# Kernel optimization log

Measured on AMD Instinct MI355X. Metric: run time of the kernel, lower is better.

## Reference

```python
"""Two layers of a hybrid decoder trunk with parallel head groups (Hymba-style).

Each layer: x + W_out[ concat( GatedDeltaNet heads , chunked gMLP spatial-gating groups ) ]
(both reading one RMSNorm'd input through ONE combined input projection), then
x + SwiGLU(RMSNorm(x)); one final RMSNorm at the end.

Input : x (BATCH, SEQ, D_MODEL) float32 plus per-layer stacked parameters.
Output: (BATCH, SEQ, D_MODEL).
"""
import jax, jax.numpy as jnp
from jax import lax
import numpy as np

D_MODEL = 1024
BATCH = 8
SEQ = 2048
DEPTH = 2

MIX_WIDTH = D_MODEL
DN_HEADS = 4
DN_HEAD_K = 128
DN_HEAD_V = 128
DN_K_WIDTH = DN_HEADS * DN_HEAD_K
DN_V_WIDTH = DN_HEADS * DN_HEAD_V
QKV_DIM = 2 * DN_K_WIDTH + DN_V_WIDTH
CONV_WIDTH = 4
DN_CHUNK = 64
GM_GROUPS = 4
GM_GROUP_DIM = 128
GM_WIDTH = GM_GROUPS * GM_GROUP_DIM
GM_CHUNK = 128
D_FF = -(-8 * D_MODEL // (3 * 256)) * 256
EPS = 1e-6

Q_OFF = 0
K_OFF = Q_OFF + DN_K_WIDTH
V_OFF = K_OFF + DN_K_WIDTH
Z_OFF = V_OFF + DN_V_WIDTH
BETA_OFF = Z_OFF + DN_V_WIDTH
A_OFF = BETA_OFF + DN_HEADS
GM_OFF = A_OFF + DN_HEADS
IN_DIM = GM_OFF + 2 * GM_WIDTH


def _rmsnorm(x, g):
    xf = x.astype(jnp.float32)
    y = xf * lax.rsqrt(jnp.mean(xf * xf, axis=-1, keepdims=True) + EPS)
    return (y * g.astype(jnp.float32)).astype(x.dtype)


def _l2norm(x):
    return x * lax.rsqrt(jnp.sum(x * x, axis=-1, keepdims=True) + EPS)


def _causal_depthwise_conv(x, w):
    c = x.shape[-1]
    return lax.conv_general_dilated(
        x, w[:, None, :].astype(x.dtype), window_strides=(1,),
        padding=((CONV_WIDTH - 1, 0),), dimension_numbers=("NWC", "WIO", "NWC"),
        feature_group_count=c)


def _gated_delta_rule(q, k, v, g, beta):
    """Chunked gated delta rule.  S_t = a_t (I - b_t k_t k_t^T) S_{t-1} + b_t k_t v_t^T,
    o_t = S_t^T q_t.  q,k (B,T,H,dk); v (B,T,H,dv); g = log a, beta (B,T,H); all float32."""
    b, t, h, dk = q.shape
    dv = v.shape[-1]
    n = t // DN_CHUNK

    def chunks(a):
        a = jnp.moveaxis(a, 2, 1)
        return a.reshape((b, h, n, DN_CHUNK) + a.shape[3:])

    q, k, v, g, beta = (chunks(a) for a in (q, k, v, g, beta))
    g = jnp.cumsum(g, axis=-1)
    idx = jnp.arange(DN_CHUNK)
    incl = idx[:, None] >= idx[None, :]
    strict = idx[:, None] > idx[None, :]
    diff = g[..., :, None] - g[..., None, :]
    decay = jnp.where(incl, jnp.exp(jnp.where(incl, diff, 0.0)), 0.0)
    k_beta = k * beta[..., None]
    v_beta = v * beta[..., None]
    a_mat = jnp.where(strict, jnp.einsum("bhncd,bhnsd->bhncs", k_beta, k) * decay, 0.0)
    eye = jnp.eye(DN_CHUNK, dtype=a_mat.dtype)
    tri = a_mat + eye
    u = lax.linalg.triangular_solve(tri, v_beta, left_side=True, lower=True)
    w = lax.linalg.triangular_solve(tri, k_beta * jnp.exp(g)[..., None], left_side=True, lower=True)
    qk = jnp.einsum("bhncd,bhnsd->bhncs", q, k) * decay

    def step(s, xs):
        q_c, k_c, u_c, w_c, g_c, qk_c = xs
        v_new = u_c - jnp.einsum("bhcd,bhde->bhce", w_c, s)
        o = (jnp.einsum("bhcd,bhde->bhce", q_c * jnp.exp(g_c)[..., None], s)
             + jnp.einsum("bhcs,bhse->bhce", qk_c, v_new))
        g_last = g_c[..., -1]
        s = (s * jnp.exp(g_last)[..., None, None]
             + jnp.einsum("bhcd,bhce->bhde", k_c * jnp.exp(g_last[..., None] - g_c)[..., None], v_new))
        return s, o

    xs = tuple(jnp.moveaxis(a, 2, 0) for a in (q, k, u, w, g, qk))
    s0 = jnp.zeros((b, h, dk, dv), jnp.float32)
    _, o = lax.scan(step, s0, xs)
    o = jnp.moveaxis(o, 0, 2).reshape(b, h, t, dv)
    return jnp.moveaxis(o, 1, 2)


def _hybrid_mixer(hn, w_in, conv_w, a_log, dt_bias, o_norm_g, ln_v_g, ln_v_b, w_s, b_s, w_out):
    b, t, _ = hn.shape
    proj = hn @ w_in

    qkv = jax.nn.silu(_causal_depthwise_conv(proj[..., Q_OFF:Z_OFF], conv_w)).astype(jnp.float32)
    q = _l2norm(qkv[..., Q_OFF:K_OFF].reshape(b, t, DN_HEADS, DN_HEAD_K)) * (DN_HEAD_K ** -0.5)
    k = _l2norm(qkv[..., K_OFF:V_OFF].reshape(b, t, DN_HEADS, DN_HEAD_K))
    v = qkv[..., V_OFF:Z_OFF].reshape(b, t, DN_HEADS, DN_HEAD_V)
    z = proj[..., Z_OFF:BETA_OFF].astype(jnp.float32).reshape(b, t, DN_HEADS, DN_HEAD_V)
    beta = jax.nn.sigmoid(proj[..., BETA_OFF:A_OFF].astype(jnp.float32))
    g = -jnp.exp(a_log.astype(jnp.float32)) * jax.nn.softplus(
        proj[..., A_OFF:GM_OFF].astype(jnp.float32) + dt_bias.astype(jnp.float32))
    o = _gated_delta_rule(q, k, v, g, beta)
    o = o * lax.rsqrt(jnp.mean(o * o, axis=-1, keepdims=True) + EPS)
    o = o * o_norm_g.astype(jnp.float32) * jax.nn.silu(z)
    o_dn = o.reshape(b, t, DN_V_WIDTH).astype(hn.dtype)

    gm = jax.nn.gelu(proj[..., GM_OFF:IN_DIM])
    u_g = gm[..., :GM_WIDTH]
    v_g = gm[..., GM_WIDTH:].astype(jnp.float32).reshape(b, t, GM_GROUPS, GM_GROUP_DIM)
    mu = jnp.mean(v_g, axis=-1, keepdims=True)
    var = jnp.mean(jnp.square(v_g - mu), axis=-1, keepdims=True)
    v_g = ((v_g - mu) * lax.rsqrt(var + EPS) * ln_v_g.reshape(GM_GROUPS, GM_GROUP_DIM)
           + ln_v_b.reshape(GM_GROUPS, GM_GROUP_DIM)).astype(hn.dtype)
    v_g = v_g.reshape(b, t // GM_CHUNK, GM_CHUNK, GM_GROUPS, GM_GROUP_DIM)
    pos = jnp.arange(GM_CHUNK)
    ws = jnp.where(pos[:, None] >= pos[None, :], w_s, 0.0).astype(hn.dtype)
    sp = jnp.einsum("gts,bnsgc->bntgc", ws, v_g) + b_s.T[:, :, None].astype(hn.dtype)
    o_gm = u_g * sp.reshape(b, t, GM_WIDTH)

    return jnp.concatenate([o_dn, o_gm], axis=-1) @ w_out


def _swiglu(h, w_gate, w_up, w_down):
    return (jax.nn.silu(h @ w_gate) * (h @ w_up)) @ w_down


def setup_inputs(seed: int = 0) -> dict:
    key = jax.random.key(seed)
    ks = jax.random.split(key, 20)
    f32 = jnp.float32
    nrm = lambda k, shape, scale: jax.random.normal(k, shape, f32) * scale
    x = jax.random.normal(ks[0], (BATCH, SEQ, D_MODEL), f32)
    norm_mix = 1.0 + nrm(ks[1], (DEPTH, D_MODEL), 0.02)
    w_in = nrm(ks[2], (DEPTH, D_MODEL, IN_DIM), D_MODEL ** -0.5)
    conv_w = nrm(ks[3], (DEPTH, CONV_WIDTH, QKV_DIM), CONV_WIDTH ** -0.5)
    a_log = jnp.log(jax.random.uniform(ks[4], (DEPTH, DN_HEADS), f32, 1.0, 16.0))
    dt = jnp.exp(jax.random.uniform(ks[5], (DEPTH, DN_HEADS), f32, np.log(1e-3), np.log(1e-1)))
    dt_bias = dt + jnp.log(-jnp.expm1(-dt))
    o_norm_g = 1.0 + nrm(ks[6], (DEPTH, DN_HEAD_V), 0.02)
    ln_v_g = 1.0 + nrm(ks[7], (DEPTH, GM_WIDTH), 0.02)
    ln_v_b = nrm(ks[8], (DEPTH, GM_WIDTH), 0.02)
    w_s = nrm(ks[9], (DEPTH, GM_GROUPS, GM_CHUNK, GM_CHUNK), GM_CHUNK ** -0.5)
    b_s = 1.0 + nrm(ks[10], (DEPTH, GM_GROUPS, GM_CHUNK), 0.02)
    w_out = nrm(ks[11], (DEPTH, MIX_WIDTH, D_MODEL), MIX_WIDTH ** -0.5)
    norm_ffn = 1.0 + nrm(ks[12], (DEPTH, D_MODEL), 0.02)
    w_gate = nrm(ks[13], (DEPTH, D_MODEL, D_FF), D_MODEL ** -0.5)
    w_up = nrm(ks[14], (DEPTH, D_MODEL, D_FF), D_MODEL ** -0.5)
    w_down = nrm(ks[15], (DEPTH, D_FF, D_MODEL), D_FF ** -0.5)
    norm_final = 1.0 + nrm(ks[16], (D_MODEL,), 0.02)
    return {"x": x, "norm_mix": norm_mix, "w_in": w_in, "conv_w": conv_w,
            "a_log": a_log, "dt_bias": dt_bias, "o_norm_g": o_norm_g,
            "ln_v_g": ln_v_g, "ln_v_b": ln_v_b, "w_s": w_s, "b_s": b_s,
            "w_out": w_out, "norm_ffn": norm_ffn, "w_gate": w_gate, "w_up": w_up,
            "w_down": w_down, "norm_final": norm_final}


def reference(x, norm_mix, w_in, conv_w, a_log, dt_bias, o_norm_g, ln_v_g, ln_v_b,
              w_s, b_s, w_out, norm_ffn, w_gate, w_up, w_down, norm_final):
    h = x
    for l in range(DEPTH):
        hn = _rmsnorm(h, norm_mix[l])
        h = h + _hybrid_mixer(hn, w_in[l], conv_w[l], a_log[l], dt_bias[l], o_norm_g[l],
                              ln_v_g[l], ln_v_b[l], w_s[l], b_s[l], w_out[l])
        h = h + _swiglu(_rmsnorm(h, norm_ffn[l]), w_gate[l], w_up[l], w_down[l])
    return _rmsnorm(h, norm_final)
```

## Files before the change

### kernel.hip

```cpp
#include <hip/hip_runtime.h>
#include <cstdio>
#include <cstdint>
namespace pg8 {
#define PG8_LAS __attribute__((address_space(3)))
typedef unsigned short bf16_t;
typedef short bf16x8 __attribute__((ext_vector_type(8)));
typedef float f32x4 __attribute__((ext_vector_type(4)));
typedef unsigned u32x4 __attribute__((ext_vector_type(4)));
constexpr int BM = 256, BK = 64, HALF = 128, HTB = HALF * BK * 2  , STAGE_BYTES = 8 * HTB, NXCD = 8, WGM = 8;

__host__ __device__ __forceinline__ int lds_byte(int r, int c) { const int st = (r >> 4) * 2 + (c >> 5), rr = r & 15, cc = c & 31, ob = rr * 64 + cc * 2; return st * 1024 + (ob ^ (((ob >> 9) & 1) << 5)); }
__host__ __device__ __forceinline__ void stage_rc(int b, int& R, int& C) { const int st = b / 1024, sb = b % 1024, swz = sb ^ (((sb >> 9) & 1) << 5); R = (st >> 1) * 16 + swz / 64; C = (st & 1) * 32 + (swz % 64) / 2; }
__host__ __device__ __forceinline__ int perm32(int rho) { const int n = rho >> 4, i = rho & 15; return 8 * (i >> 2) + 4 * n + (i & 3); }

struct Unit { int pm, pn; };
struct Gemm { const bf16_t* A; const bf16_t* Bt; int M, N, K; };

struct StaticOrder {
    int nM, nN, nwg, G, c;
    __host__ __device__ void init(int M, int N, int G_, int c_) { nM = M / BM; nN = N / BM; nwg = nM * nN; G = G_; c = c_; }
    __host__ __device__ bool next(int i, Unit& u) const {
        const long L = (long)i * G + c; if (L >= nwg) return false;
        int wgid = (int)L; { const int q = nwg / NXCD, r = nwg % NXCD, xcd = wgid % NXCD, off = wgid / NXCD; wgid = (xcd < r ? xcd * (q + 1) : r * (q + 1) + (xcd - r) * q) + off; }
        const int nig = WGM * nN, gid = wgid / nig, fm = gid * WGM, gsz = (nM - fm) < WGM ? (nM - fm) : WGM;
        u.pm = fm + ((wgid % nig) % gsz); u.pn = (wgid % nig) / gsz; return true;
    }
    __device__ __forceinline__ void a_ready(const Unit&) const {}
    __device__ __forceinline__ void done(const Unit&) const {}
};

typedef float f32x2_t __attribute__((ext_vector_type(2))); typedef __bf16 bf16x2_t __attribute__((ext_vector_type(2)));
__device__ __forceinline__ unsigned cvt_pk_bf16(float lo, float hi) { f32x2_t v = {lo, hi}; bf16x2_t b = __builtin_convertvector(v, bf16x2_t); return __builtin_bit_cast(unsigned, b); }
typedef float f32x2 __attribute__((ext_vector_type(2)));
typedef unsigned u32x2 __attribute__((ext_vector_type(2)));
constexpr float RMS_EPS = 1e-6f;
__device__ __forceinline__ float fast_sigmoid(float x) { return __builtin_amdgcn_rcpf(1.0f + __builtin_amdgcn_exp2f(-1.4426950408889634f * x)); }
__device__ __forceinline__ float silu_f(float x) { return x * fast_sigmoid(x); }
__device__ __forceinline__ float gelu_tanh_f(float x) { const float z = 1.5957691216057308f * (x + 0.044715f * x * x * x); return x * fast_sigmoid(z); }
__device__ __forceinline__ float row_rs(const float* ssq, int row) { const f32x4 s = *(const f32x4*)(ssq + (size_t)row * 4); return 1.0f / sqrtf(((s[0] + s[1]) + (s[2] + s[3])) * (1.0f / 1024.0f) + RMS_EPS); }

struct EpiProj {
    static constexpr bool PERM = true, AFTER_DRAIN = false;
    bf16_t* qkv; bf16_t* ocat; bf16_t* vg; const float* ssq;
    __device__ __forceinline__ void operator()(const f32x4 (&acc)[2][2][4][2], const Unit& u, int wr, int wc, int fr, int fq) const {
        const int pn = u.pn; bf16_t* base; int ldc, colt, act;
        if (pn < 6) { base = qkv; ldc = 1536; colt = 256 * pn; act = 0; }
        else if (pn < 8) { base = ocat; ldc = 1024; colt = 256 * (pn - 6); act = 1; }
        else if (pn < 10) { base = ocat; ldc = 1024; colt = 512 + 256 * (pn - 8); act = 2; }
        else { base = vg; ldc = 512; colt = 256 * (pn - 10); act = 2; }
        const int row0 = u.pm * BM + wr * 64 + fr, col0 = colt + wc * 32 + 8 * fq;
#pragma unroll
        for (int ai = 0; ai < 2; ++ai)
#pragma unroll
            for (int m = 0; m < 4; ++m) { const int r = row0 + ai * HALF + m * 16; const float rs = row_rs(ssq, r); bf16_t* rowp = base + (size_t)r * ldc + col0;
#pragma unroll
                for (int bj = 0; bj < 2; ++bj) { f32x4 v0 = acc[ai][bj][m][0] * rs, v1 = acc[ai][bj][m][1] * rs;
                    if (act == 1) {
#pragma unroll
                        for (int e = 0; e < 4; ++e) { v0[e] = silu_f(v0[e]); v1[e] = silu_f(v1[e]); } }
                    else if (act == 2) {
#pragma unroll
                        for (int e = 0; e < 4; ++e) { v0[e] = gelu_tanh_f(v0[e]); v1[e] = gelu_tanh_f(v1[e]); } }
                    u32x4 w; w.x = cvt_pk_bf16(v0[0], v0[1]); w.y = cvt_pk_bf16(v0[2], v0[3]); w.z = cvt_pk_bf16(v1[0], v1[1]); w.w = cvt_pk_bf16(v1[2], v1[3]);
                    *(u32x4*)(rowp + bj * HALF) = w; } }
    }
};

struct EpiSwiglu {
    static constexpr bool PERM = true, AFTER_DRAIN = false;
    bf16_t* hid; const float* ssq;
    __device__ __forceinline__ void operator()(const f32x4 (&acc)[2][2][4][2], const Unit& u, int wr, int wc, int fr, int fq) const {
        const int row0 = u.pm * BM + wr * 64 + fr, col0 = u.pn * HALF + wc * 32 + 8 * fq;
#pragma unroll
        for (int ai = 0; ai < 2; ++ai)
#pragma unroll
            for (int m = 0; m < 4; ++m) { const int r = row0 + ai * HALF + m * 16; const float rs = row_rs(ssq, r);
                f32x4 g0 = acc[ai][0][m][0] * rs, g1 = acc[ai][0][m][1] * rs, u0 = acc[ai][1][m][0] * rs, u1 = acc[ai][1][m][1] * rs;
#pragma unroll
                for (int e = 0; e < 4; ++e) { g0[e] = silu_f(g0[e]) * u0[e]; g1[e] = silu_f(g1[e]) * u1[e]; }
                u32x4 w; w.x = cvt_pk_bf16(g0[0], g0[1]); w.y = cvt_pk_bf16(g0[2], g0[3]); w.z = cvt_pk_bf16(g1[0], g1[1]); w.w = cvt_pk_bf16(g1[2], g1[3]);
                *(u32x4*)(hid + (size_t)r * 2816 + col0) = w; }
    }
};

struct EpiRes {
    static constexpr bool PERM = false, AFTER_DRAIN = true;
    const float* base; float* out; bf16_t* hb; float* ssq;
    __device__ __forceinline__ void fused(f32x4 (&acc)[2][2][4][2], const Unit& u, int wr, int wc, int fr, int fq, PG8_LAS unsigned char* lds, int wid, int lane) const {
        PG8_LAS float* P = (PG8_LAS float*)lds;
        const int col0 = u.pn * BM + wc * 32 + 4 * fq;
#pragma unroll
        for (int ai = 0; ai < 2; ++ai)
#pragma unroll
            for (int m = 0; m < 4; ++m) { const int rl = ai * HALF + wr * 64 + m * 16 + fr; const size_t off = (size_t)(u.pm * BM + rl) * 1024 + col0; float s = 0.f;
#pragma unroll
                for (int bj = 0; bj < 2; ++bj)
#pragma unroll
                    for (int n = 0; n < 2; ++n) { const f32x4 b = *(const f32x4*)(base + off + bj * HALF + n * 16); const f32x4 o = b + acc[ai][bj][m][n];
                        *(f32x4*)(out + off + bj * HALF + n * 16) = o; u32x2 w; w.x = cvt_pk_bf16(o[0], o[1]); w.y = cvt_pk_bf16(o[2], o[3]);
                        *(u32x2*)(hb + off + bj * HALF + n * 16) = w; s += (o[0] * o[0] + o[1] * o[1]) + (o[2] * o[2] + o[3] * o[3]); }
                s += __shfl_xor(s, 16); s += __shfl_xor(s, 32);
                if (fq == 0) P[rl * 4 + wc] = s;
                if (m & 1) asm volatile("" ::: "memory"); }
        asm volatile("s_waitcnt lgkmcnt(0)" ::: "memory"); __builtin_amdgcn_s_barrier(); asm volatile("" ::: "memory");
        const int tid = wid * 64 + lane;
        if (tid < 256) { const float t = (P[tid * 4 + 0] + P[tid * 4 + 1]) + (P[tid * 4 + 2] + P[tid * 4 + 3]); ssq[(size_t)(u.pm * BM + tid) * 4 + u.pn] = t; }
        asm volatile("s_waitcnt lgkmcnt(0)" ::: "memory"); __builtin_amdgcn_s_barrier(); asm volatile("" ::: "memory");
    }
};

template <class Epi, class Sched, bool ALIGN_EPI = false, bool SP2 = false>
__device__ __forceinline__ void gemm_phase(PG8_LAS unsigned char* lds, const Gemm g, const Sched& S, const Epi& E, const int wave_id  ) {
    int tid_ = wave_id * 64 + (int)__builtin_amdgcn_mbcnt_hi(~0u, __builtin_amdgcn_mbcnt_lo(~0u, 0u)); asm volatile("" : "+v"(tid_));
    const int tid = tid_, wid = __builtin_amdgcn_readfirstlane(tid >> 6), lane = tid & 63, wr = wid >> 2, wc = wid & 3, fr = lane & 15, fq = lane >> 4;
    const int K = g.K, nt = K / BK;
    unsigned voffA[2], voffB[2];
#pragma unroll
    for (int i = 0; i < 2; ++i) { int R, C; stage_rc(tid * 16 + i * 8192, R, C); const int Rb = Epi::PERM ? ((R & ~31) + perm32(R & 31)) : R;
        voffA[i] = (unsigned)(R * K + C) * 2u; voffB[i] = (unsigned)(Rb * K + C) * 2u; }
    const size_t kstep = (size_t)(BK * 2);
    const size_t hstep = (size_t)HALF * K * 2;
    const size_t tstep = 2 * hstep;
    const unsigned ldsw = (unsigned)wid * 1024u;
    const int aoff = lds_byte(wr * 64 + fr, fq * 8), boff = lds_byte(wc * 32 + fr, fq * 8);
#define PG8_SA(b, h) (((b) * 2 + (h)) * HTB)
#define PG8_SB(b, h) ((4 + (b) * 2 + (h)) * HTB)
#define PG8_STAGE(bufoff, gbase, voff) do { _Pragma("unroll") for (int _i = 0; _i < 2; ++_i) \
        __builtin_amdgcn_global_load_lds((const unsigned*)((const char*)(gbase) + (voff)[_i]), (PG8_LAS unsigned*)(lds + (bufoff) + ldsw + _i * 8192), 16, 0, 0); } while (0)
#define PG8_LDA(dst, b, h) do { _Pragma("unroll") for (int m = 0; m < 4; ++m) _Pragma("unroll") for (int k = 0; k < 2; ++k) dst[m][k] = *(const PG8_LAS bf16x8*)(lds + PG8_SA(b, h) + aoff + m * 2048 + k * 1024); } while (0)
#define PG8_LDB(dst, b, h) do { _Pragma("unroll") for (int n = 0; n < 2; ++n) _Pragma("unroll") for (int k = 0; k < 2; ++k) dst[n][k] = *(const PG8_LAS bf16x8*)(lds + PG8_SB(b, h) + boff + n * 2048 + k * 1024); } while (0)
#define PG8_MMA(ai, bj, At, Bt) do { __builtin_amdgcn_s_setprio(1); _Pragma("unroll") for (int m = 0; m < 4; ++m) _Pragma("unroll") for (int n = 0; n < 2; ++n) _Pragma("unroll") for (int k = 0; k < 2; ++k) \
        acc[ai][bj][m][n] = __builtin_amdgcn_mfma_f32_16x16x32_bf16(Bt[n][k], At[m][k], acc[ai][bj][m][n], 0, 0, 0); __builtin_amdgcn_s_setprio(0); } while (0)
#define PG8_WAIT_V(n) asm volatile("s_waitcnt vmcnt(" #n ")" ::: "memory")
#define PG8_WAIT_L(n) asm volatile("s_waitcnt lgkmcnt(" #n ")" ::: "memory")
#define PG8_BAR __builtin_amdgcn_s_barrier()
#define PG8_SCHED __builtin_amdgcn_sched_barrier(0)
    Unit cur, nxt; int ui = 0;
    if (!S.next(0, cur)) return;
    f32x4 acc[2][2][4][2];
#pragma unroll
    for (int a = 0; a < 2; ++a)
#pragma unroll
        for (int b = 0; b < 2; ++b)
#pragma unroll
            for (int m = 0; m < 4; ++m)
#pragma unroll
                for (int n = 0; n < 2; ++n) acc[a][b][m][n] = (f32x4){0.f, 0.f, 0.f, 0.f};
    bf16x8 At[4][2], B0[2][2], B1[2][2];
    const char* cA = (const char*)g.A + (size_t)cur.pm * tstep; const char* cB = (const char*)g.Bt + (size_t)cur.pn * tstep;
    S.a_ready(cur);
    if constexpr (SP2) {
        PG8_STAGE(PG8_SB(0, 0), cB, voffB); PG8_STAGE(PG8_SB(0, 1), cB + hstep, voffB); PG8_STAGE(PG8_SA(0, 0), cA, voffA); PG8_STAGE(PG8_SA(0, 1), cA + hstep, voffA);
        if (wr == 1) PG8_BAR;
        PG8_WAIT_V(2); PG8_BAR;
        PG8_STAGE(PG8_SB(1, 0), cB + kstep, voffB); PG8_STAGE(PG8_SA(1, 0), cA + kstep, voffA); PG8_STAGE(PG8_SB(1, 1), cB + hstep + kstep, voffB);
        PG8_WAIT_V(6); PG8_BAR;
    } else {
        PG8_STAGE(PG8_SB(0, 0), cB, voffB); PG8_STAGE(PG8_SA(0, 0), cA, voffA); PG8_STAGE(PG8_SB(0, 1), cB + hstep, voffB); PG8_STAGE(PG8_SA(0, 1), cA + hstep, voffA);
        if (wr == 1) PG8_BAR;
        PG8_WAIT_V(4); PG8_BAR;
        PG8_STAGE(PG8_SB(1, 0), cB + kstep, voffB); PG8_STAGE(PG8_SA(1, 0), cA + kstep, voffA); PG8_STAGE(PG8_SB(1, 1), cB + hstep + kstep, voffB);
        PG8_WAIT_V(6); PG8_BAR;
    }
    for (;;) {
        const bool has_next = S.next(ui + 1, nxt);
        const char* nA = has_next ? (const char*)g.A + (size_t)nxt.pm * tstep : cA; const char* nB = has_next ? (const char*)g.Bt + (size_t)nxt.pn * tstep : cB;
        for (int t = 0; t < nt; t += 2) {
            const bool last = (t == nt - 2);
            const char* a1 = cA + (size_t)(t + 1) * kstep;
            const char* a2 = last ? nA : cA + (size_t)(t + 2) * kstep; const char* b2 = last ? nB : cB + (size_t)(t + 2) * kstep;
            const char* a3 = a2 + kstep; const char* b3 = b2 + kstep;
            if (last && has_next) S.a_ready(nxt);
            if constexpr (SP2) {
            PG8_LDB(B0, 0, 0); PG8_LDB(B1, 0, 1); PG8_SCHED; PG8_LDA(At, 0, 0); PG8_STAGE(PG8_SA(1, 1), a1 + hstep, voffA);
            PG8_WAIT_V(8); PG8_WAIT_L(0); PG8_BAR; PG8_MMA(0, 0, At, B0); PG8_MMA(0, 1, At, B1); PG8_BAR; PG8_SCHED;
            PG8_LDA(At, 0, 1); PG8_STAGE(PG8_SB(0, 0), b2, voffB); PG8_STAGE(PG8_SB(0, 1), b2 + hstep, voffB); PG8_STAGE(PG8_SA(0, 0), a2, voffA);
            PG8_WAIT_V(8); PG8_WAIT_L(0); PG8_BAR; PG8_MMA(1, 0, At, B0); PG8_MMA(1, 1, At, B1); PG8_BAR; PG8_SCHED;
            PG8_LDB(B0, 1, 0); PG8_LDB(B1, 1, 1); PG8_SCHED; PG8_LDA(At, 1, 0); PG8_STAGE(PG8_SA(0, 1), a2 + hstep, voffA);
            PG8_WAIT_V(8); PG8_WAIT_L(0); PG8_BAR; PG8_MMA(0, 0, At, B0); PG8_MMA(0, 1, At, B1); PG8_BAR; PG8_SCHED;
            PG8_LDA(At, 1, 1); PG8_STAGE(PG8_SB(1, 0), b3, voffB); PG8_STAGE(PG8_SB(1, 1), b3 + hstep, voffB); PG8_STAGE(PG8_SA(1, 0), a3, voffA);
            PG8_WAIT_V(8); PG8_WAIT_L(0); PG8_BAR; PG8_MMA(1, 0, At, B0); PG8_MMA(1, 1, At, B1); PG8_BAR; PG8_SCHED;
            } else {
            PG8_LDB(B0, 0, 0); PG8_SCHED; PG8_LDA(At, 0, 0); PG8_STAGE(PG8_SA(1, 1), a1 + hstep, voffA);
            PG8_WAIT_L(8); PG8_BAR; PG8_WAIT_L(0); PG8_MMA(0, 0, At, B0); PG8_BAR; PG8_SCHED;
            PG8_LDB(B1, 0, 1); PG8_STAGE(PG8_SB(0, 0), b2, voffB);
            PG8_BAR; PG8_WAIT_L(0); PG8_MMA(0, 1, At, B1); PG8_BAR;
            PG8_LDA(At, 0, 1); PG8_STAGE(PG8_SA(0, 0), a2, voffA);
            PG8_BAR; PG8_WAIT_L(0); PG8_MMA(1, 0, At, B0); PG8_BAR; PG8_SCHED;
            PG8_STAGE(PG8_SB(0, 1), b2 + hstep, voffB);
            PG8_WAIT_V(6); PG8_BAR; PG8_MMA(1, 1, At, B1); PG8_BAR;
            PG8_LDB(B0, 1, 0); PG8_SCHED; PG8_LDA(At, 1, 0); PG8_STAGE(PG8_SA(0, 1), a2 + hstep, voffA);
            PG8_WAIT_L(8); PG8_BAR; PG8_WAIT_L(0); PG8_MMA(0, 0, At, B0); PG8_BAR; PG8_SCHED;
            PG8_LDB(B1, 1, 1); PG8_STAGE(PG8_SB(1, 0), b3, voffB);
            PG8_BAR; PG8_WAIT_L(0); PG8_MMA(0, 1, At, B1); PG8_BAR;
            PG8_LDA(At, 1, 1); PG8_STAGE(PG8_SA(1, 0), a3, voffA);
            PG8_BAR; PG8_WAIT_L(0); PG8_MMA(1, 0, At, B0); PG8_BAR; PG8_SCHED;
            PG8_STAGE(PG8_SB(1, 1), b3 + hstep, voffB);
            PG8_WAIT_V(6); PG8_BAR; PG8_MMA(1, 1, At, B1); PG8_BAR;
            }
        }
        if constexpr (ALIGN_EPI) { if (wr == 0) PG8_BAR; }
        if constexpr (!Epi::AFTER_DRAIN) { E(acc, cur, wr, wc, fr, fq); S.done(cur); }
        if (!has_next) break;
#pragma unroll
        for (int a = 0; a < 2; ++a)
#pragma unroll
            for (int b = 0; b < 2; ++b)
#pragma unroll
                for (int m = 0; m < 4; ++m)
#pragma unroll
                    for (int n = 0; n < 2; ++n) acc[a][b][m][n] = (f32x4){0.f, 0.f, 0.f, 0.f};
        cur = nxt; cA = nA; cB = nB; ++ui;
        if constexpr (ALIGN_EPI) { if (wr == 1) PG8_BAR; }
    }
    PG8_WAIT_V(0);
    if constexpr (!ALIGN_EPI) { if (wr == 0) PG8_BAR; }
    PG8_BAR;
    if constexpr (Epi::AFTER_DRAIN) { E.fused(acc, cur, wr, wc, fr, fq, lds, wid, lane); S.done(cur); }
#undef PG8_SA
#undef PG8_SB
#undef PG8_STAGE
#undef PG8_LDA
#undef PG8_LDB
#undef PG8_MMA
#undef PG8_WAIT_V
#undef PG8_WAIT_L
#undef PG8_BAR
#undef PG8_SCHED
}
}

constexpr int NWAVES = 8;
#ifndef MK_N_LAUNCHES
#define MK_N_LAUNCHES 1
#endif
constexpr int N_PHASES = 12;
constexpr int BATCH = 8, T = 2048, D = 1024, M = BATCH * T, DEPTH = 2;
constexpr int NPROJ = 3072, IN_DIM = 3080, QKV = 1536, DFF = 2816, NGU = 2 * DFF;
constexpr int NH = 4, DK = 128, CH = 64, NCH = T / CH;
constexpr int GMC = 128;
constexpr size_t WS_CTL = 0, CTL_BYTES = 1u << 20;
constexpr size_t SZ_WIN = (size_t)NPROJ * D * 2, SZ_WBA = 16 * D * 2, SZ_WOUT = (size_t)D * D * 2, SZ_WGU = (size_t)NGU * D * 2, SZ_WDN = (size_t)D * DFF * 2, SZ_WSB = 4 * 128 * 128 * 2;
constexpr size_t SZ_WL = SZ_WIN + SZ_WBA + SZ_WOUT + SZ_WGU + SZ_WDN + SZ_WSB;
constexpr size_t WS_W = WS_CTL + CTL_BYTES;
constexpr size_t OFF_WIN = 0, OFF_WBA = OFF_WIN + SZ_WIN, OFF_WOUT = OFF_WBA + SZ_WBA, OFF_WGU = OFF_WOUT + SZ_WOUT, OFF_WDN = OFF_WGU + SZ_WGU, OFF_WSB = OFF_WDN + SZ_WDN;
constexpr size_t WS_BG = WS_W + DEPTH * SZ_WL;
constexpr size_t WS_SSQ = WS_BG + (size_t)M * 8 * 4;
constexpr size_t WS_HB = WS_SSQ + (size_t)M * 4 * 4;
constexpr size_t WS_R = WS_HB + (size_t)M * D * 2;
constexpr size_t WS_QKV = WS_R;
constexpr size_t WS_OCAT = WS_QKV + (size_t)M * QKV * 2;
constexpr size_t WS_VG = WS_OCAT + (size_t)M * D * 2;
constexpr size_t WS_RING = WS_VG + (size_t)M * 512 * 2;
constexpr size_t WS_HID = WS_R;
constexpr int SL_WN = 0, SL_QG = 16384, SL_KGT = 32768, SL_QK = 49152, SL_UT = 57344, SL_MISC = 73728, SLOT_BYTES = 73984;
constexpr size_t WS_SSAVE = WS_RING + (size_t)32 * NCH * SLOT_BYTES;
constexpr size_t WS_END = WS_SSAVE + (size_t)32 * 512 * 128;
static_assert((size_t)M * DFF * 2 <= WS_RING - WS_R, "hidden overlay fits");
static_assert(WS_END <= 268435456ull, "d_ws map fits 256 MiB");
constexpr int CW_BAR = 4096;
constexpr int CW_FLAG = 16384;
static_assert((CW_FLAG + 2 * 32 * 32 * 16) * 4 <= (int)CTL_BYTES, "ctl words");
constexpr int RING_BYTES = 131072, MISC_OFF = RING_BYTES + 320, LDS_BYTES = 147456;

#define GAS __attribute__((address_space(1)))
#define LAS __attribute__((address_space(3)))
typedef unsigned short bf16;
typedef unsigned v4u __attribute__((ext_vector_type(4)));
typedef unsigned v2u __attribute__((ext_vector_type(2)));
typedef float f32x4 __attribute__((ext_vector_type(4)));
typedef float f32x2 __attribute__((ext_vector_type(2)));
typedef short bf16x8 __attribute__((ext_vector_type(8)));
typedef short bf16x4 __attribute__((ext_vector_type(4)));
typedef GAS unsigned gu32;
#define RLX_AGENT __ATOMIC_RELAXED, __HIP_MEMORY_SCOPE_AGENT
#define LDS_WAIT() asm volatile("s_waitcnt lgkmcnt(0)" ::: "memory")
#define VM_WAIT() asm volatile("s_waitcnt vmcnt(0)" ::: "memory")
__device__ __forceinline__ unsigned pk2(float lo, float hi) { return pg8::cvt_pk_bf16(lo, hi); }
__device__ __forceinline__ float bf_lo(unsigned u) { return __uint_as_float(u << 16); }
__device__ __forceinline__ float bf_hi(unsigned u) { return __uint_as_float(u & 0xffff0000u); }
__device__ __forceinline__ float bf2f(unsigned short s) { return __uint_as_float((unsigned)s << 16); }
__device__ __forceinline__ float wave_sum(float v) {
#pragma unroll
    for (int o = 1; o < 64; o <<= 1) v += __shfl_xor(v, o);
    return v;
}
__device__ __forceinline__ bf16x8 mk8(v2u a, v2u b) { v4u t; t.x = a.x; t.y = a.y; t.z = b.x; t.w = b.y; return __builtin_bit_cast(bf16x8, t); }
__device__ __forceinline__ v2u pk4(f32x4 v) { v2u r; r.x = pk2(v[0], v[1]); r.y = pk2(v[2], v[3]); return r; }
__device__ __forceinline__ v2u pk4n(f32x4 v) { v2u r; r.x = pk2(-v[0], -v[1]); r.y = pk2(-v[2], -v[3]); return r; }
#define MFMA16(a, b, c) __builtin_amdgcn_mfma_f32_16x16x32_bf16((a), (b), (c), 0, 0, 0)
__device__ __forceinline__ void st16_wt(__amdgpu_buffer_rsrc_t r, unsigned off, v4u v) { __builtin_amdgcn_raw_buffer_store_b128(v, r, (int)off, 0, 16); }

#define XB_TMO      128
#define XB_XCNT(j)  (256  + 64 * (j))
#define XB_XSUB(j)  (1280 + 64 * (j))
#define XB_XGEN(j)  (2304 + 64 * (j))
#define XB_TOP      3328
#define XB_TOPGEN   3392
#define XCD_BAR_WORDS 3456
#define XB_SPIN_CAP (1u << 18)
__device__ __forceinline__ unsigned xb_ld(unsigned* p)              { return __hip_atomic_load(p, __ATOMIC_RELAXED, __HIP_MEMORY_SCOPE_AGENT); }
__device__ __forceinline__ unsigned xb_add(unsigned* p, unsigned v) { return __hip_atomic_fetch_add(p, v, __ATOMIC_RELAXED, __HIP_MEMORY_SCOPE_AGENT); }
__device__ __forceinline__ unsigned xb_xcc_id() { return (unsigned)__builtin_amdgcn_s_getreg((3 << 11) | 20) & 0xFu; }
#define XB_SPIN(cond, bar) do { unsigned _sp = 0; while (cond) { __builtin_amdgcn_s_sleep(1); \
    if ((++_sp & 255u) == 0u) { if (xb_ld(&(bar)[XB_TMO])) break; if (_sp > XB_SPIN_CAP) { atomicAdd(&(bar)[XB_TMO], 1u); break; } } } } while (0)
struct XcdBarrier { unsigned* bar; unsigned x; volatile LAS unsigned* st; };
__device__ __forceinline__ XcdBarrier xcd_barrier_post(unsigned* bar, volatile LAS unsigned* st) {
    XcdBarrier b; b.bar = bar; b.x = xb_xcc_id(); b.st = st;
    if (threadIdx.x == 0) (void)xb_add(&bar[XB_XCNT(b.x)], 1u);
    return b;
}
__device__ __forceinline__ void xcd_barrier_complete(unsigned* bar, unsigned x, unsigned& nloc, unsigned& nx) {
    const unsigned G = gridDim.x * gridDim.y * gridDim.z;
    unsigned sum, cnt, mine, sp = 0u;
    for (;;) {
        sum = 0u; cnt = 0u; mine = 0u;
#pragma unroll
        for (unsigned j = 0; j < 16; ++j) { const unsigned c = xb_ld(&bar[XB_XCNT(j)]); sum += c; cnt += (c > 0u) ? 1u : 0u; mine = (j == x) ? c : mine; }
        if (sum == G) break;
        __builtin_amdgcn_s_sleep(1);
        if ((++sp & 255u) == 0u) { if (xb_ld(&bar[XB_TMO])) break; if (sp > XB_SPIN_CAP) { atomicAdd(&bar[XB_TMO], 1u); break; } }
    }
    nloc = mine > 0u ? mine : 1u; nx = cnt > 0u ? cnt : 1u;
}
__device__ __forceinline__ void xcd_barrier(const XcdBarrier& b, const int wave_id) {
    asm volatile("s_waitcnt vmcnt(0)" ::: "memory");
    __syncthreads();
    if (wave_id == 0 && __builtin_amdgcn_mbcnt_hi(~0u, __builtin_amdgcn_mbcnt_lo(~0u, 0u)) == 0u) {
        unsigned* bar = b.bar;
        __builtin_amdgcn_s_waitcnt(0);
        unsigned nloc = b.st[0], nx = b.st[1];
        if (nloc == 0u) { xcd_barrier_complete(bar, b.x, nloc, nx); b.st[0] = nloc; b.st[1] = nx; }
        const unsigned old = xb_add(&bar[XB_XSUB(b.x)], 1u);
        const unsigned gen = old / nloc;
        if (old + 1u == (gen + 1u) * nloc) {
            __builtin_amdgcn_fence(__ATOMIC_RELEASE, "agent");
            asm volatile("s_waitcnt vmcnt(0)" ::: "memory");
            const unsigned og = xb_add(&bar[XB_TOP], 1u);
            const unsigned tg = og / nx;
            if (og + 1u == (tg + 1u) * nx) xb_add(&bar[XB_TOPGEN], 1u);
            else XB_SPIN(xb_ld(&bar[XB_TOPGEN]) == tg, bar);
            __builtin_amdgcn_fence(__ATOMIC_ACQUIRE, "agent");
            xb_add(&bar[XB_XGEN(b.x)], 1u);
            asm volatile("s_waitcnt vmcnt(0)" ::: "memory");
        } else {
            XB_SPIN(xb_ld(&bar[XB_XGEN(b.x)]) == gen, bar);
            __builtin_amdgcn_fence(__ATOMIC_ACQUIRE, "agent");
            asm volatile("s_waitcnt vmcnt(0)" ::: "memory");
        }
    }
    __syncthreads();
}

struct Args { const float* in[17]; float* out; unsigned char* ws; int ph_lo, ph_hi; };
#define CAS __attribute__((address_space(4)))
struct Frame {
    LAS unsigned char* lds;
    int tid, lane, wave, G, vcu;
    const CAS Args* A;
};
struct LayerW { bf16 *win, *wba, *wout, *wgu, *wdn, *wsb; };
__device__ __forceinline__ LayerW layer_w(unsigned char* ws, int l) {
    unsigned char* b = ws + WS_W + (size_t)l * SZ_WL; LayerW w;
    w.win = (bf16*)(b + OFF_WIN); w.wba = (bf16*)(b + OFF_WBA); w.wout = (bf16*)(b + OFF_WOUT); w.wgu = (bf16*)(b + OFF_WGU); w.wdn = (bf16*)(b + OFF_WDN); w.wsb = (bf16*)(b + OFF_WSB);
    return w;
}

__device__ __forceinline__ void p0_transpose_item(const float* W, int K, int N, int k0, int nsrc0, bf16* WT, int drow0, const float* scale, LAS float* scr, int lane) {
#pragma unroll 8
    for (int i = 0; i < 32; ++i) { const int kk = 2 * i + (lane >> 5); float v = W[(size_t)(k0 + kk) * N + nsrc0 + (lane & 31)]; if (scale) v *= scale[k0 + kk]; scr[kk * 33 + (lane & 31)] = v; }
    LDS_WAIT(); asm volatile("" ::: "memory");
    const int c = lane & 7;
#pragma unroll
    for (int j = 0; j < 4; ++j) { const int n = (lane >> 3) + 8 * j; const LAS float* s = scr + (8 * c) * 33 + n;
        v4u o; o.x = pk2(s[0 * 33], s[1 * 33]); o.y = pk2(s[2 * 33], s[3 * 33]); o.z = pk2(s[4 * 33], s[5 * 33]); o.w = pk2(s[6 * 33], s[7 * 33]);
        *(GAS v4u*)(WT + (size_t)(drow0 + n) * K + k0 + 8 * c) = o; }
    LDS_WAIT(); asm volatile("" ::: "memory");
}
__device__ __forceinline__ void p0_prologue(Frame& F) {
    LAS float* scr = (LAS float*)(F.lds + F.wave * 16384);
    const int gw = F.vcu * NWAVES + F.wave, NGW = F.G * NWAVES;
    constexpr int I_IN = (D / 64) * (NPROJ / 32), I_OUT = (D / 64) * (D / 32), I_GU = (D / 64) * (NGU / 32), I_DN = (DFF / 64) * (D / 32), I_L = I_IN + I_OUT + I_GU + I_DN;
    for (int it = gw; it < DEPTH * I_L; it += NGW) {
        const int l = it / I_L; int r = it % I_L; const LayerW w = layer_w(F.A->ws, l);
        if (r < I_IN) { const int nb = r % (NPROJ / 32), kb = r / (NPROJ / 32); const int nd = nb * 32, ns = nd + (nd >= 2048 ? 8 : 0);
            p0_transpose_item(F.A->in[2] + (size_t)l * D * IN_DIM, D, IN_DIM, kb * 64, ns, w.win, nd, F.A->in[1] + l * D, scr, F.lane); continue; } r -= I_IN;
        if (r < I_OUT) { const int nb = r % (D / 32), kb = r / (D / 32);
            p0_transpose_item(F.A->in[11] + (size_t)l * D * D, D, D, kb * 64, nb * 32, w.wout, nb * 32, nullptr, scr, F.lane); continue; } r -= I_OUT;
        if (r < I_GU) { const int nb = r % (NGU / 32), kb = r / (NGU / 32); const int tile = nb >> 3, j = nb & 7;
            const float* src = (j < 4 ? F.A->in[13] : F.A->in[14]) + (size_t)l * D * DFF;
            p0_transpose_item(src, D, DFF, kb * 64, tile * 128 + (j & 3) * 32, w.wgu, nb * 32, F.A->in[12] + l * D, scr, F.lane); continue; } r -= I_GU;
        { const int nb = r % (D / 32), kb = r / (D / 32);
            p0_transpose_item(F.A->in[15] + (size_t)l * DFF * D, DFF, D, kb * 64, nb * 32, w.wdn, nb * 32, nullptr, scr, F.lane); }
    }
    const int gt = F.vcu * (NWAVES * 64) + F.tid, NGT = F.G * NWAVES * 64;
    for (int i = gt; i < DEPTH * 16 * D; i += NGT) { const int l = i / (16 * D), j = (i / D) & 15, k = i % D;
        const float v = j < 8 ? F.A->in[2][(size_t)l * D * IN_DIM + (size_t)k * IN_DIM + 2048 + j] * F.A->in[1][l * D + k] : 0.f;
        layer_w(F.A->ws, l).wba[j * D + k] = (bf16)(pk2(v, 0.f) & 0xffffu); }
    for (int i = gt; i < DEPTH * 4 * 128 * 128; i += NGT) { const int l = i / (4 * 128 * 128), e = i % (4 * 128 * 128), t = (e >> 7) & 127, s = e & 127;
        const float v = (t >= s) ? F.A->in[9][i] : 0.f; layer_w(F.A->ws, l).wsb[e] = (bf16)(pk2(v, 0.f) & 0xffffu); }
    bf16* hb = (bf16*)(F.A->ws + WS_HB); float* ssq = (float*)(F.A->ws + WS_SSQ);
    for (int m = gw; m < M; m += NGW) {
        const GAS f32x4* xr = (const GAS f32x4*)(F.A->in[0] + (size_t)m * D) + F.lane; f32x4 v[4]; float s = 0.f;
#pragma unroll
        for (int j = 0; j < 4; ++j) { v[j] = xr[64 * j]; s += (v[j].x * v[j].x + v[j].y * v[j].y) + (v[j].z * v[j].z + v[j].w * v[j].w); }
        s = wave_sum(s);
        GAS v2u* o8 = (GAS v2u*)(hb + (size_t)m * D) + F.lane;
#pragma unroll
        for (int j = 0; j < 4; ++j) { v2u o; o.x = pk2(v[j].x, v[j].y); o.y = pk2(v[j].z, v[j].w); o8[64 * j] = o; }
        if (F.lane == 0) *(GAS f32x4*)(ssq + (size_t)m * 4) = (f32x4){s, 0.f, 0.f, 0.f};
    }
}

__device__ __forceinline__ void ba_rows(Frame& F, int l, int row0) {
    const bf16* hb = (const bf16*)(F.A->ws + WS_HB); const bf16* wba = layer_w(F.A->ws, l).wba; const float* ssq = (const float*)(F.A->ws + WS_SSQ); float* bg = (float*)(F.A->ws + WS_BG);
    const int fr = F.lane & 15, fq = F.lane >> 4, w = F.wave;
    f32x4 acc[4];
#pragma unroll
    for (int m = 0; m < 4; ++m) acc[m] = (f32x4){0.f, 0.f, 0.f, 0.f};
#pragma unroll
    for (int ks = 0; ks < 4; ++ks) { const int k0 = 128 * w + 32 * ks + 8 * fq;
        const bf16x8 b = *(const GAS bf16x8*)(wba + (size_t)fr * D + k0);
#pragma unroll
        for (int m = 0; m < 4; ++m) { const bf16x8 a = *(const GAS bf16x8*)(hb + (size_t)(row0 + 16 * m + fr) * D + k0); acc[m] = MFMA16(a, b, acc[m]); } }
    LAS float* part = (LAS float*)F.lds;
#pragma unroll
    for (int m = 0; m < 4; ++m)
#pragma unroll
        for (int r = 0; r < 4; ++r) part[(w * 64 + 16 * m + 4 * fq + r) * 16 + fr] = acc[m][r];
    LDS_WAIT(); __syncthreads();
    { const int row = F.tid >> 3, j = F.tid & 7; float s = 0.f;
#pragma unroll
      for (int ww = 0; ww < 8; ++ww) s += part[(ww * 64 + row) * 16 + j];
      s *= pg8::row_rs(ssq, row0 + row);
      float o;
      if (j < 4) o = 1.0f / (1.0f + __expf(-s));
      else { const float z = s + F.A->in[5][l * 4 + (j - 4)]; const float sp = z > 20.f ? z : log1pf(__expf(z)); o = -__expf(F.A->in[4][l * 4 + (j - 4)]) * sp; }
      bg[(size_t)(row0 + row) * 8 + j] = o; }
    __syncthreads();
}

constexpr int PK_KB = 0, PK_QB = 17408, PK_VT = 34816, PK_KT = 69632, PK_AF = 104448, PK_TD = 121856, PK_GC = 124928, PK_QKT = 132096;
constexpr int SC_W = 0, SC_Q = 17408, SC_K = 34816, SC_QK = 53248, SC_O = 62464;

__device__ __forceinline__ void delta_prep_item(Frame& F, int l, int b, int h, int n, unsigned char* slot, gu32* flag) {
    const __amdgpu_buffer_rsrc_t srs = __builtin_amdgcn_make_buffer_rsrc(slot, 0, SLOT_BYTES, 0x00020000);
    const bf16* qkv = (const bf16*)(F.A->ws + WS_QKV); const float* bg = (const float*)(F.A->ws + WS_BG); const float* convw = F.A->in[3] + (size_t)l * 4 * QKV;
    LAS unsigned char* L = F.lds; int lane_ = F.lane; asm volatile("" : "+v"(lane_));
    const int lane = lane_, w = F.wave, tid = w * 64 + lane, fr = lane & 15, fq = lane >> 4;
    const int t0 = n * CH, R0 = b * T + t0;
    float gc, bval;
    { const float gv = bg[(size_t)(R0 + lane) * 8 + 4 + h]; bval = bg[(size_t)(R0 + lane) * 8 + h]; gc = gv;
#pragma unroll
      for (int o = 1; o < 64; o <<= 1) { const float t = __shfl_up(gc, o); if (lane >= o) gc += t; } }
    const float glast = __shfl(gc, 63);
    if (w == 0) { ((LAS float*)(L + PK_GC))[lane] = gc; ((LAS float*)(L + PK_GC))[64 + lane] = bval; }
    float eg[8], ek[8], be[8];
#pragma unroll
    for (int i = 0; i < 8; ++i) { const float g_i = __shfl(gc, 8 * w + i); eg[i] = __expf(g_i); ek[i] = __expf(glast - g_i); be[i] = __shfl(bval, 8 * w + i); }
#ifndef SK_A
    const int ch = 2 * lane;
#pragma unroll 1
    for (int X = 0; X < 3; ++X) { const int XX = (X == 0) ? 1 : (X == 1 ? 0 : 2);
        const int colx = XX * 512 + h * 128 + ch;
        float cw0[4], cw1[4];
#pragma unroll
        for (int j = 0; j < 4; ++j) { const f32x2 c2 = *(const GAS f32x2*)(convw + (size_t)j * QKV + colx); cw0[j] = c2.x; cw1[j] = c2.y; }
        float x0[11], x1[11];
#pragma unroll
        for (int rr = 0; rr < 11; ++rr) { const int tt = t0 + 8 * w + rr - 3; unsigned u = 0u; if (tt >= 0) u = *(const GAS unsigned*)(qkv + (size_t)(R0 + 8 * w + rr - 3) * QKV + colx); x0[rr] = bf_lo(u); x1[rr] = bf_hi(u); }
        float y0[8], y1[8];
#pragma unroll
        for (int i = 0; i < 8; ++i) { float a0 = 0.f, a1 = 0.f;
#pragma unroll
            for (int j = 0; j < 4; ++j) { a0 += cw0[j] * x0[i + j]; a1 += cw1[j] * x1[i + j]; }
            y0[i] = pg8::silu_f(a0); y1[i] = pg8::silu_f(a1); }
        if (XX < 2) {
#pragma unroll
            for (int i = 0; i < 8; ++i) { const float sq = wave_sum(y0[i] * y0[i] + y1[i] * y1[i]); const float rn = (XX == 0 ? 0.08838834764831845f : 1.0f) / sqrtf(sq + 1e-6f); y0[i] *= rn; y1[i] *= rn; } }
        if (XX == 0) {
#pragma unroll
            for (int i = 0; i < 8; ++i) { const int c = 8 * w + i;
                *(LAS unsigned*)(L + PK_QB + c * 272 + ch * 2) = pk2(y0[i], y1[i]); }
        } else if (XX == 1) {
#pragma unroll
            for (int i = 0; i < 8; ++i) { const int c = 8 * w + i; *(LAS unsigned*)(L + PK_KB + c * 272 + ch * 2) = pk2(y0[i], y1[i]); }
            { v4u kg; kg.x = pk2(y0[0] * ek[0], y0[1] * ek[1]); kg.y = pk2(y0[2] * ek[2], y0[3] * ek[3]); kg.z = pk2(y0[4] * ek[4], y0[5] * ek[5]); kg.w = pk2(y0[6] * ek[6], y0[7] * ek[7]);
              st16_wt(srs, SL_KGT + ((ch) * 64 + 8 * w) * 2, kg);
              kg.x = pk2(y1[0] * ek[0], y1[1] * ek[1]); kg.y = pk2(y1[2] * ek[2], y1[3] * ek[3]); kg.z = pk2(y1[4] * ek[4], y1[5] * ek[5]); kg.w = pk2(y1[6] * ek[6], y1[7] * ek[7]);
              st16_wt(srs, SL_KGT + ((ch + 1) * 64 + 8 * w) * 2, kg); }
            LAS float* kt = (LAS float*)(L + PK_KT + ch * 272 + 8 * w * 4);
            *(LAS f32x4*)kt = (f32x4){y0[0] * be[0] * eg[0], y0[1] * be[1] * eg[1], y0[2] * be[2] * eg[2], y0[3] * be[3] * eg[3]};
            *(LAS f32x4*)(kt + 4) = (f32x4){y0[4] * be[4] * eg[4], y0[5] * be[5] * eg[5], y0[6] * be[6] * eg[6], y0[7] * be[7] * eg[7]};
            *(LAS f32x4*)(kt + 68) = (f32x4){y1[0] * be[0] * eg[0], y1[1] * be[1] * eg[1], y1[2] * be[2] * eg[2], y1[3] * be[3] * eg[3]};
            *(LAS f32x4*)(kt + 72) = (f32x4){y1[4] * be[4] * eg[4], y1[5] * be[5] * eg[5], y1[6] * be[6] * eg[6], y1[7] * be[7] * eg[7]};
        } else {
            LAS float* vt = (LAS float*)(L + PK_VT + ch * 272 + 8 * w * 4);
            *(LAS f32x4*)vt = (f32x4){y0[0] * be[0], y0[1] * be[1], y0[2] * be[2], y0[3] * be[3]};
            *(LAS f32x4*)(vt + 4) = (f32x4){y0[4] * be[4], y0[5] * be[5], y0[6] * be[6], y0[7] * be[7]};
            *(LAS f32x4*)(vt + 68) = (f32x4){y1[0] * be[0], y1[1] * be[1], y1[2] * be[2], y1[3] * be[3]};
            *(LAS f32x4*)(vt + 72) = (f32x4){y1[4] * be[4], y1[5] * be[5], y1[6] * be[6], y1[7] * be[7]};
        }
        asm volatile("" ::: "memory");
    }
#endif
    if (tid == 0) st16_wt(srs, SL_MISC, (v4u){__float_as_uint(__expf(glast)), 0u, 0u, 0u});
    LDS_WAIT(); __syncthreads();
    const LAS float* GC = (const LAS float*)(L + PK_GC); const LAS float* BE = GC + 64;
#ifndef SK_B1
    for (int fi = w; fi < 10; fi += 8) { const int mb = fi >= 6 ? 3 : (fi >= 3 ? 2 : (fi >= 1 ? 1 : 0)), sb = fi - (mb * (mb + 1)) / 2;
        f32x4 acc = (f32x4){0.f, 0.f, 0.f, 0.f};
#pragma unroll
        for (int ks = 0; ks < 4; ++ks) { const bf16x8 a = *(const LAS bf16x8*)(L + PK_KB + (16 * mb + fr) * 272 + (32 * ks + 8 * fq) * 2); const bf16x8 bb = *(const LAS bf16x8*)(L + PK_KB + (16 * sb + fr) * 272 + (32 * ks + 8 * fq) * 2); acc = MFMA16(a, bb, acc); }
        const int s = 16 * sb + fr; const float gs = GC[s];
#pragma unroll
        for (int r = 0; r < 4; ++r) { const int c = 16 * mb + 4 * fq + r; const float v = (c > s) ? acc[r] * BE[c] * __expf(fminf(GC[c] - gs, 0.f)) : 0.f; ((LAS float*)(L + PK_AF))[c * 68 + s] = v; } }
#endif
    LDS_WAIT(); __syncthreads();
#ifndef SK_C
    if (w < 4) { const int cc = fr; float t[16];
#pragma unroll
        for (int j = 0; j < 16; ++j) t[j] = (j == cc) ? 1.f : 0.f;
#pragma unroll
        for (int r = 1; r < 16; ++r) { const LAS f32x4* arow = (const LAS f32x4*)((const LAS float*)(L + PK_AF) + (16 * w + r) * 68 + 16 * w); float a = t[r];
            f32x4 av[4];
#pragma unroll
            for (int j4 = 0; j4 < 4; ++j4) if (4 * j4 < r) av[j4] = arow[j4];
#pragma unroll
            for (int j = 0; j < r; ++j) a -= av[j >> 2][j & 3] * t[j];
            t[r] = a; asm volatile("" ::: "memory"); }
        if (lane < 16) {
#pragma unroll
            for (int r = 0; r < 16; ++r) *(LAS unsigned short*)(L + PK_TD + (16 * w + r) * 48 + cc * 2) = (unsigned short)(pk2(r == cc ? 0.f : t[r], 0.f) & 0xffffu); }
    } else { const int mb = w - 4; const int c = 16 * mb + fr; const float gcc = GC[c];
#pragma unroll 1
        for (int sb = 0; sb < 4; ++sb) { v2u o; o.x = 0u; o.y = 0u;
            if (sb <= mb) { f32x4 acc = (f32x4){0.f, 0.f, 0.f, 0.f};
#pragma unroll
                for (int ks = 0; ks < 4; ++ks) { const bf16x8 kf = *(const LAS bf16x8*)(L + PK_KB + (16 * sb + fr) * 272 + (32 * ks + 8 * fq) * 2); const bf16x8 qf = *(const LAS bf16x8*)(L + PK_QB + (16 * mb + fr) * 272 + (32 * ks + 8 * fq) * 2); acc = MFMA16(kf, qf, acc); }
                f32x4 v;
#pragma unroll
                for (int r = 0; r < 4; ++r) { const int s = 16 * sb + 4 * fq + r; v[r] = (c >= s) ? acc[r] * __expf(fminf(gcc - GC[s], 0.f)) : 0.f; }
                o = pk4(v); }
            *(LAS v2u*)(L + PK_QKT + c * 144 + (16 * sb + 4 * fq) * 2) = o; } }
#endif
    LDS_WAIT(); __syncthreads();
#ifndef SK_D
    {
        const LAS float* AF = (const LAS float*)(L + PK_AF);
        const v2u z2 = (v2u){0u, 0u};
        bf16x8 td[4];
#pragma unroll
        for (int bb = 0; bb < 4; ++bb) td[bb] = mk8(*(const LAS v2u*)(L + PK_TD + (16 * bb + fr) * 48 + 4 * fq * 2), z2);
        const bf16x8 a10 = mk8(pk4n(*(const LAS f32x4*)(AF + (16 + fr) * 68 + 4 * fq)), z2);
        const bf16x8 a2x = mk8(pk4n(*(const LAS f32x4*)(AF + (32 + fr) * 68 + 4 * fq)), pk4n(*(const LAS f32x4*)(AF + (32 + fr) * 68 + 16 + 4 * fq)));
        const bf16x8 a3a = mk8(pk4n(*(const LAS f32x4*)(AF + (48 + fr) * 68 + 4 * fq)), pk4n(*(const LAS f32x4*)(AF + (48 + fr) * 68 + 16 + 4 * fq)));
        const bf16x8 a3b = mk8(pk4n(*(const LAS f32x4*)(AF + (48 + fr) * 68 + 32 + 4 * fq)), z2);
#pragma unroll
        for (int f = 0; f < 2; ++f) { const int n0 = 32 * w + 16 * f; const bool isU = n0 < 128; const int col = (n0 & 127) + fr;
            const LAS float* img = (const LAS float*)(L + (isU ? PK_VT : PK_KT) + col * 272);
            f32x4 X0 = *(const LAS f32x4*)(img + 4 * fq), X1 = *(const LAS f32x4*)(img + 16 + 4 * fq), X2 = *(const LAS f32x4*)(img + 32 + 4 * fq), X3 = *(const LAS f32x4*)(img + 48 + 4 * fq);
            X0 = MFMA16(td[0], mk8(pk4(X0), z2), X0);
            X1 = MFMA16(a10, mk8(pk4(X0), z2), X1); X1 = MFMA16(td[1], mk8(pk4(X1), z2), X1);
            const bf16x8 x01 = mk8(pk4(X0), pk4(X1));
            X2 = MFMA16(a2x, x01, X2); X2 = MFMA16(td[2], mk8(pk4(X2), z2), X2);
            X3 = MFMA16(a3a, x01, X3); X3 = MFMA16(a3b, mk8(pk4(X2), z2), X3); X3 = MFMA16(td[3], mk8(pk4(X3), z2), X3);
            if (isU) { LAS unsigned char* up = L + PK_VT + col * 272 + 4 * fq * 2;
                *(LAS v2u*)(up) = pk4(X0); *(LAS v2u*)(up + 32) = pk4(X1); *(LAS v2u*)(up + 64) = pk4(X2); *(LAS v2u*)(up + 96) = pk4(X3); }
            else { LAS unsigned char* wp = L + PK_KB + (4 * fq) * 272 + col * 2;
#pragma unroll
                for (int r = 0; r < 4; ++r) { *(LAS unsigned short*)(wp + (r) * 272) = (unsigned short)(pk2(-X0[r], 0.f) & 0xffffu); *(LAS unsigned short*)(wp + (16 + r) * 272) = (unsigned short)(pk2(-X1[r], 0.f) & 0xffffu);
                    *(LAS unsigned short*)(wp + (32 + r) * 272) = (unsigned short)(pk2(-X2[r], 0.f) & 0xffffu); *(LAS unsigned short*)(wp + (48 + r) * 272) = (unsigned short)(pk2(-X3[r], 0.f) & 0xffffu); } }
        }
    }
#endif
    LDS_WAIT(); __syncthreads();
#pragma unroll
    for (int i = 0; i < 2; ++i) { const int idx = tid + 512 * i, row = idx >> 4, c16 = idx & 15;
        st16_wt(srs, SL_WN + row * 256 + c16 * 16, *(const LAS v4u*)(L + PK_KB + row * 272 + c16 * 16));
        const v4u q = *(const LAS v4u*)(L + PK_QB + row * 272 + c16 * 16); const float e = __expf(GC[row]);
        st16_wt(srs, SL_QG + row * 256 + c16 * 16, (v4u){pk2(bf_lo(q.x) * e, bf_hi(q.x) * e), pk2(bf_lo(q.y) * e, bf_hi(q.y) * e), pk2(bf_lo(q.z) * e, bf_hi(q.z) * e), pk2(bf_lo(q.w) * e, bf_hi(q.w) * e)}); }
#pragma unroll
    for (int i = 0; i < 2; ++i) { const int idx = tid + 512 * i, row = idx >> 3, c16 = idx & 7; st16_wt(srs, SL_UT + row * 128 + c16 * 16, *(const LAS v4u*)(L + PK_VT + row * 272 + c16 * 16)); }
    { const int row = tid >> 3, c16 = tid & 7; st16_wt(srs, SL_QK + row * 128 + c16 * 16, *(const LAS v4u*)(L + PK_QKT + row * 144 + c16 * 16)); }
    asm volatile("s_waitcnt vmcnt(0)" ::: "memory");
    __syncthreads();
    if (tid == 0) __hip_atomic_store(flag, 1u, RLX_AGENT);
}

__device__ __forceinline__ void scan_wait(gu32* flag, gu32* tmo) {
    unsigned sp = 0;
    while ((unsigned)__builtin_amdgcn_readfirstlane(__hip_atomic_load(flag, RLX_AGENT)) == 0u) {
        __builtin_amdgcn_s_sleep(2);
        if ((++sp & 1023u) == 0u) { if (__hip_atomic_load(tmo, RLX_AGENT) != 0u) break; if (sp > (1u << 22)) { __hip_atomic_store(tmo, 1u, RLX_AGENT); break; } } }
    __builtin_amdgcn_fence(__ATOMIC_ACQUIRE, "agent");
    asm volatile("s_waitcnt vmcnt(0)" ::: "memory");
}
struct ScanPre { v4u w[2], q[2], k[2], qk, z0, z1; v2u u[4]; float dl; };
__device__ __forceinline__ void scan_load(ScanPre& P, const unsigned char* slot, const bf16* zrow, int tid, int w, int fr, int fq) {
#pragma unroll
    for (int i = 0; i < 2; ++i) { const int idx = tid + 512 * i;
        P.w[i] = *(const GAS v4u*)(slot + SL_WN + idx * 16); P.q[i] = *(const GAS v4u*)(slot + SL_QG + idx * 16); P.k[i] = *(const GAS v4u*)(slot + SL_KGT + idx * 16); }
    P.qk = *(const GAS v4u*)(slot + SL_QK + tid * 16);
#pragma unroll
    for (int m = 0; m < 4; ++m) P.u[m] = *(const GAS v2u*)(slot + SL_UT + ((16 * w + fr) * 64 + 16 * m + 4 * fq) * 2);
    P.dl = *(const GAS float*)(slot + SL_MISC);
    P.z0 = *(const GAS v4u*)zrow; P.z1 = *(const GAS v4u*)(zrow + 8);
}
__device__ __forceinline__ void delta_scan(Frame& F, int l, int bh) {
    const int b = bh >> 2, h = bh & 3; LAS unsigned char* L = F.lds; const int w = F.wave;
    bf16* ocat = (bf16*)(F.A->ws + WS_OCAT); const float* ong = F.A->in[6] + l * 128;
    gu32* flags = (gu32*)(F.A->ws + WS_CTL) + CW_FLAG + (size_t)((l * 32 + bh) * 32) * 16; gu32* tmo = (gu32*)(F.A->ws + WS_CTL) + CW_BAR + XB_TMO;
    const unsigned char* slot0 = F.A->ws + WS_RING + (size_t)(bh * NCH) * SLOT_BYTES;
    f32x4 S[8];
#pragma unroll
    for (int f = 0; f < 8; ++f) S[f] = (f32x4){0.f, 0.f, 0.f, 0.f};
    ScanPre P;
    { int lane_ = F.lane; asm volatile("" : "+v"(lane_)); const int lane = lane_, tid = w * 64 + lane, fr = lane & 15, fq = lane >> 4;
      if (w == 0) scan_wait(flags, tmo);
      __syncthreads();
      scan_load(P, slot0, ocat + (size_t)(b * T + (tid >> 3)) * D + h * 128 + 16 * (tid & 7), tid, w, fr, fq); }
#pragma unroll 1
    for (int n = 0; n < NCH; ++n) {
        int lane_ = F.lane; asm volatile("" : "+v"(lane_)); const int lane = lane_, tid = w * 64 + lane, fr = lane & 15, fq = lane >> 4;
#pragma unroll
        for (int i = 0; i < 2; ++i) { const int idx = tid + 512 * i;
            *(LAS v4u*)(L + SC_W + (idx >> 4) * 272 + (idx & 15) * 16) = P.w[i]; *(LAS v4u*)(L + SC_Q + (idx >> 4) * 272 + (idx & 15) * 16) = P.q[i];
            *(LAS v4u*)(L + SC_K + (idx >> 3) * 144 + (idx & 7) * 16) = P.k[i]; }
        *(LAS v4u*)(L + SC_QK + (tid >> 3) * 144 + (tid & 7) * 16) = P.qk;
        f32x4 vn[4], o[4];
#pragma unroll
        for (int m = 0; m < 4; ++m) { vn[m] = (f32x4){bf_lo(P.u[m].x), bf_hi(P.u[m].x), bf_lo(P.u[m].y), bf_hi(P.u[m].y)}; o[m] = (f32x4){0.f, 0.f, 0.f, 0.f}; }
        const float dl = P.dl; const v4u zc0 = P.z0, zc1 = P.z1;
        if (n + 1 < NCH && w == 0) scan_wait(flags + (n + 1) * 16, tmo);
        LDS_WAIT(); __syncthreads();
        if (n + 1 < NCH) scan_load(P, slot0 + (size_t)(n + 1) * SLOT_BYTES, ocat + (size_t)(b * T + (n + 1) * CH + (tid >> 3)) * D + h * 128 + 16 * (tid & 7), tid, w, fr, fq);
        bf16x8 Sb[4];
#pragma unroll
        for (int ks = 0; ks < 4; ++ks) Sb[ks] = mk8(pk4(S[2 * ks]), pk4(S[2 * ks + 1]));
#pragma unroll
        for (int m = 0; m < 4; ++m)
#pragma unroll
            for (int ks = 0; ks < 4; ++ks) { const LAS unsigned char* p = L + (16 * m + fr) * 272 + (32 * ks + 4 * fq) * 2;
                vn[m] = MFMA16(mk8(*(const LAS v2u*)(p + SC_W), *(const LAS v2u*)(p + SC_W + 32)), Sb[ks], vn[m]);
                o[m] = MFMA16(mk8(*(const LAS v2u*)(p + SC_Q), *(const LAS v2u*)(p + SC_Q + 32)), Sb[ks], o[m]); }
        bf16x8 Vb[2];
#pragma unroll
        for (int kc = 0; kc < 2; ++kc) Vb[kc] = mk8(pk4(vn[2 * kc]), pk4(vn[2 * kc + 1]));
#pragma unroll
        for (int m = 0; m < 4; ++m)
#pragma unroll
            for (int kc = 0; kc < 2; ++kc) { const LAS unsigned char* p = L + SC_QK + (16 * m + fr) * 144 + (32 * kc + 4 * fq) * 2; o[m] = MFMA16(mk8(*(const LAS v2u*)p, *(const LAS v2u*)(p + 32)), Vb[kc], o[m]); }
#pragma unroll
        for (int f = 0; f < 8; ++f) { S[f] = S[f] * dl;
#pragma unroll
            for (int kc = 0; kc < 2; ++kc) { const LAS unsigned char* p = L + SC_K + (16 * f + fr) * 144 + (32 * kc + 4 * fq) * 2; S[f] = MFMA16(mk8(*(const LAS v2u*)p, *(const LAS v2u*)(p + 32)), Vb[kc], S[f]); } }
#pragma unroll
        for (int m = 0; m < 4; ++m)
#pragma unroll
            for (int r = 0; r < 4; ++r) ((LAS float*)(L + SC_O))[(16 * m + 4 * fq + r) * 132 + 16 * w + fr] = o[m][r];
        LDS_WAIT(); __syncthreads();
        {
            const int row = tid >> 3, seg = tid & 7; const LAS float* orow = (const LAS float*)(L + SC_O) + row * 132 + 16 * seg;
            f32x4 v[4]; float s = 0.f;
#pragma unroll
            for (int j = 0; j < 4; ++j) { v[j] = *(const LAS f32x4*)(orow + 4 * j); s += (v[j].x * v[j].x + v[j].y * v[j].y) + (v[j].z * v[j].z + v[j].w * v[j].w); }
            s += __shfl_xor(s, 1); s += __shfl_xor(s, 2); s += __shfl_xor(s, 4);
            const float rs = 1.0f / sqrtf(s * (1.0f / 128.0f) + 1e-6f);
            bf16* zp = ocat + (size_t)(b * T + n * CH + row) * D + h * 128 + 16 * seg;
            const unsigned zz[8] = {zc0.x, zc0.y, zc0.z, zc0.w, zc1.x, zc1.y, zc1.z, zc1.w}; unsigned oo[8];
#pragma unroll
            for (int j = 0; j < 8; ++j) { const int e = 16 * seg + 2 * j; const float a = v[j >> 1][(2 * j) & 3] * rs * ong[e] * bf_lo(zz[j]); const float c = v[j >> 1][(2 * j + 1) & 3] * rs * ong[e + 1] * bf_hi(zz[j]); oo[j] = pk2(a, c); }
            *(GAS v4u*)zp = (v4u){oo[0], oo[1], oo[2], oo[3]}; *(GAS v4u*)(zp + 8) = (v4u){oo[4], oo[5], oo[6], oo[7]};
        }
    }
    __syncthreads();
}

__device__ __forceinline__ void gmlp_item(Frame& F, int l, int item) {
    const int g = item & 3, n = (item >> 2) & 15, b = item >> 6; const int R0 = b * T + n * GMC;
    const bf16* vg = (const bf16*)(F.A->ws + WS_VG); bf16* ocat = (bf16*)(F.A->ws + WS_OCAT); const bf16* wsb = layer_w(F.A->ws, l).wsb + (size_t)g * 128 * 128;
    const float* lng = F.A->in[7] + l * 512 + g * 128; const float* lnb = F.A->in[8] + l * 512 + g * 128; const float* bs = F.A->in[10] + (size_t)l * 512 + g * 128;
    LAS unsigned char* L = F.lds; int lane_ = F.lane; asm volatile("" : "+v"(lane_)); const int lane = lane_, w = F.wave, fr = lane & 15, fq = lane >> 4;
    { const int ch = 2 * lane; const float g0 = lng[ch], g1 = lng[ch + 1], b0 = lnb[ch], b1 = lnb[ch + 1]; float y0[16], y1[16];
#pragma unroll
      for (int i = 0; i < 16; ++i) { const unsigned u = *(const GAS unsigned*)(vg + (size_t)(R0 + 16 * w + i) * 512 + g * 128 + ch); const float a0 = bf_lo(u), a1 = bf_hi(u);
          const float mu = wave_sum(a0 + a1) * (1.0f / 128.0f); const float d0 = a0 - mu, d1 = a1 - mu; const float var = wave_sum(d0 * d0 + d1 * d1) * (1.0f / 128.0f); const float rs = 1.0f / sqrtf(var + 1e-6f);
          y0[i] = d0 * rs * g0 + b0; y1[i] = d1 * rs * g1 + b1; }
      *(LAS v4u*)(L + ch * 272 + 32 * w) = (v4u){pk2(y0[0], y0[1]), pk2(y0[2], y0[3]), pk2(y0[4], y0[5]), pk2(y0[6], y0[7])};
      *(LAS v4u*)(L + ch * 272 + 32 * w + 16) = (v4u){pk2(y0[8], y0[9]), pk2(y0[10], y0[11]), pk2(y0[12], y0[13]), pk2(y0[14], y0[15])};
      *(LAS v4u*)(L + (ch + 1) * 272 + 32 * w) = (v4u){pk2(y1[0], y1[1]), pk2(y1[2], y1[3]), pk2(y1[4], y1[5]), pk2(y1[6], y1[7])};
      *(LAS v4u*)(L + (ch + 1) * 272 + 32 * w + 16) = (v4u){pk2(y1[8], y1[9]), pk2(y1[10], y1[11]), pk2(y1[12], y1[13]), pk2(y1[14], y1[15])}; }
    LDS_WAIT(); __syncthreads();
    const int t = 16 * w + fr; const int nks = (16 * w + 15) / 32 + 1;
    bf16x8 wf[4];
#pragma unroll
    for (int ks = 0; ks < 4; ++ks) wf[ks] = (ks < nks) ? *(const GAS bf16x8*)(wsb + (size_t)t * 128 + 32 * ks + 8 * fq) : (bf16x8){0, 0, 0, 0, 0, 0, 0, 0};
    const float bst = bs[t];
#pragma unroll
    for (int nf = 0; nf < 8; ++nf) { f32x4 acc = (f32x4){0.f, 0.f, 0.f, 0.f};
#pragma unroll
        for (int ks = 0; ks < 4; ++ks) if (ks < nks) { const bf16x8 vf = *(const LAS bf16x8*)(L + (16 * nf + fr) * 272 + (32 * ks + 8 * fq) * 2); acc = MFMA16(vf, wf[ks], acc); }
        bf16* up = ocat + (size_t)(R0 + t) * D + 512 + g * 128 + 16 * nf + 4 * fq; const v2u u = *(const GAS v2u*)up;
        v2u o; o.x = pk2(bf_lo(u.x) * (acc[0] + bst), bf_hi(u.x) * (acc[1] + bst)); o.y = pk2(bf_lo(u.y) * (acc[2] + bst), bf_hi(u.y) * (acc[3] + bst));
        *(GAS v2u*)up = o; }
    __syncthreads();
}

__device__ __forceinline__ void final_norm(Frame& F) {
    const int gw = F.vcu * NWAVES + F.wave, NGW = F.G * NWAVES; const float* ssq = (const float*)(F.A->ws + WS_SSQ); const float* gn = F.A->in[16];
    f32x4 gv[4];
#pragma unroll
    for (int j = 0; j < 4; ++j) gv[j] = *(const GAS f32x4*)(gn + 4 * F.lane + 256 * j);
    for (int m = gw; m < M; m += NGW) { const float rs = pg8::row_rs(ssq, m); GAS f32x4* xr = (GAS f32x4*)(F.A->out + (size_t)m * D) + F.lane;
#pragma unroll
        for (int j = 0; j < 4; ++j) { f32x4 v = xr[64 * j]; v = v * rs * gv[j]; xr[64 * j] = v; } }
}

__global__ void __launch_bounds__(NWAVES * 64, 2) hyb_fwd(Args args) {
    extern __shared__ __attribute__((aligned(16))) unsigned char lds[];
    Frame F;
    F.lds = (LAS unsigned char*)lds;
    F.tid = threadIdx.x; F.lane = F.tid & 63; F.wave = __builtin_amdgcn_readfirstlane(F.tid >> 6);
    const int wave0 = F.wave;
    F.G = gridDim.x; { const int bx = blockIdx.x; F.vcu = (F.G % 8 == 0) ? (bx % 8) * (F.G / 8) + bx / 8 : bx; }
    F.A = (const CAS Args*)__builtin_amdgcn_kernarg_segment_ptr();
    gu32* ctl = (gu32*)(args.ws + WS_CTL);
    volatile LAS unsigned* MISC = (volatile LAS unsigned*)(F.lds + MISC_OFF);
    for (int u = F.tid; u < 1024 / 4; u += NWAVES * 64) ((LAS unsigned*)(F.lds + RING_BYTES))[u] = 0u;
    __syncthreads();
    const int lo = args.ph_lo, hi = args.ph_hi;
    const bool multi = (hi - lo) > 1;
    XcdBarrier bar; bar.bar = (unsigned*)(ctl + CW_BAR); bar.x = 0; bar.st = nullptr;
    if (multi) bar = xcd_barrier_post((unsigned*)(ctl + CW_BAR), MISC + 8);
#define RELAUNDER() do { int t_ = wave0 * 64 + (int)__builtin_amdgcn_mbcnt_hi(~0u, __builtin_amdgcn_mbcnt_lo(~0u, 0u)); asm volatile("" : "+v"(t_)); F.tid = t_; F.lane = t_ & 63; F.wave = wave0; const CAS Args* a_ = (const CAS Args*)__builtin_amdgcn_kernarg_segment_ptr(); asm volatile("" : "+s"(a_)); F.A = a_; } while (0)
#define IN(k) (lo <= (k) && (k) < hi)
#define SEAM(k) do { if (IN(k) && IN((k) + 1)) xcd_barrier(bar, wave0); } while (0)
#define WSP(off) (F.A->ws + (off))
#ifndef NO_P0
    if (IN(0)) { RELAUNDER(); p0_prologue(F); }
#endif
    SEAM(0);
#pragma unroll 1
    for (int l = 0; l < DEPTH; ++l) { const int pb = 1 + 5 * l;
        if (IN(pb)) {
            RELAUNDER();
#ifndef NO_G1
            { pg8::Gemm g{(bf16*)WSP(WS_HB), layer_w(F.A->ws, l).win, M, NPROJ, D}; pg8::StaticOrder S; S.init(M, NPROJ, F.G, (int)blockIdx.x);
              pg8::EpiProj E{(bf16*)WSP(WS_QKV), (bf16*)WSP(WS_OCAT), (bf16*)WSP(WS_VG), (const float*)WSP(WS_SSQ)};
              pg8::gemm_phase<pg8::EpiProj, pg8::StaticOrder, true, true>(F.lds, g, S, E, wave0); }
#endif
#ifndef NO_BA
            RELAUNDER();
            for (int r0 = 64 * (int)blockIdx.x; r0 < M; r0 += 64 * F.G) ba_rows(F, l, r0);
#endif
        } SEAM(pb);
        if (IN(pb + 1)) {
            RELAUNDER();
            if ((int)blockIdx.x < 32) {
#ifndef NO_DELTA
                delta_scan(F, l, (int)blockIdx.x);
#endif
            } else { const int p = (int)blockIdx.x - 32, np = F.G - 32;
#ifndef NO_DELTA
#pragma unroll 1
                for (int j = p; j < 32 * NCH; j += np) { const int bh = j & 31, n = j >> 5;
                    delta_prep_item(F, l, bh >> 2, bh & 3, n, F.A->ws + WS_RING + (size_t)(bh * NCH + n) * SLOT_BYTES, (gu32*)(F.A->ws + WS_CTL) + CW_FLAG + (size_t)((l * 32 + bh) * 32 + n) * 16); }
#endif
#ifndef NO_GMLP
#pragma unroll 1
                for (int it = p; it < 512; it += np) gmlp_item(F, l, it);
#endif
            }
        } SEAM(pb + 1);
        if (IN(pb + 2)) {
            RELAUNDER();
#ifndef NO_G2
            pg8::Gemm g{(bf16*)WSP(WS_OCAT), layer_w(F.A->ws, l).wout, M, D, D}; pg8::StaticOrder S; S.init(M, D, F.G, (int)blockIdx.x);
            pg8::EpiRes E{l == 0 ? F.A->in[0] : F.A->out, F.A->out, (bf16*)WSP(WS_HB), (float*)WSP(WS_SSQ)};
            pg8::gemm_phase<pg8::EpiRes, pg8::StaticOrder, false, true>(F.lds, g, S, E, wave0);
#endif
        } SEAM(pb + 2);
        if (IN(pb + 3)) {
            RELAUNDER();
#ifndef NO_G3
            pg8::Gemm g{(bf16*)WSP(WS_HB), layer_w(F.A->ws, l).wgu, M, NGU, D}; pg8::StaticOrder S; S.init(M, NGU, F.G, (int)blockIdx.x);
            pg8::EpiSwiglu E{(bf16*)WSP(WS_HID), (const float*)WSP(WS_SSQ)};
            pg8::gemm_phase<pg8::EpiSwiglu, pg8::StaticOrder, true, true>(F.lds, g, S, E, wave0);
#endif
        } SEAM(pb + 3);
        if (IN(pb + 4)) {
            RELAUNDER();
#ifndef NO_G4
            pg8::Gemm g{(bf16*)WSP(WS_HID), layer_w(F.A->ws, l).wdn, M, D, DFF}; pg8::StaticOrder S; S.init(M, D, F.G, (int)blockIdx.x);
            pg8::EpiRes E{F.A->out, F.A->out, (bf16*)WSP(WS_HB), (float*)WSP(WS_SSQ)};
            pg8::gemm_phase<pg8::EpiRes, pg8::StaticOrder, false, true>(F.lds, g, S, E, wave0);
#endif
        } SEAM(pb + 4);
    }
#ifndef NO_FN
    if (IN(11)) { RELAUNDER(); final_norm(F); }
#endif
#undef IN
#undef SEAM
}

extern "C" void kernel_launch(void* const* d_in, const int* in_sizes, int n_in, void* d_out, int out_size, void* d_ws, size_t ws_size, hipStream_t stream) {
    static int grid = 0;
    if (grid == 0) {
        if (n_in != 17 || in_sizes[0] != M * D || out_size != M * D || ws_size < WS_END) { fprintf(stderr, "kernel_launch: unexpected shapes (n_in %d, in0 %d, out %d, ws %zu < %zu)\n", n_in, n_in > 0 ? in_sizes[0] : -1, out_size, ws_size, (size_t)WS_END); grid = -1; return; }
        int dev = 0, cus = 0, per_cu = 0;
        if (hipGetDevice(&dev) != hipSuccess || hipDeviceGetAttribute(&cus, hipDeviceAttributeMultiprocessorCount, dev) != hipSuccess) { grid = -1; return; }
        if (hipFuncSetAttribute((const void*)hyb_fwd, hipFuncAttributeMaxDynamicSharedMemorySize, LDS_BYTES) != hipSuccess) { fprintf(stderr, "kernel_launch: hipFuncSetAttribute failed\n"); grid = -1; return; }
        if (hipOccupancyMaxActiveBlocksPerMultiprocessor(&per_cu, (const void*)hyb_fwd, NWAVES * 64, LDS_BYTES) != hipSuccess || per_cu < 1) { fprintf(stderr, "kernel_launch: occupancy query says %d blocks per CU\n", per_cu); per_cu = 1; }
        (void)hipGetLastError();
        grid = cus;
    }
    if (grid < 0) return;
    (void)hipMemsetAsync((char*)d_ws + WS_CTL, 0, CTL_BYTES, stream);
    Args a{};
    for (int i = 0; i < 17; ++i) a.in[i] = (const float*)d_in[i];
    a.out = (float*)d_out; a.ws = (unsigned char*)d_ws;
    if (MK_N_LAUNCHES == 1) {
        a.ph_lo = 0; a.ph_hi = N_PHASES;
        void* params[] = {&a};
        hipError_t e = hipLaunchCooperativeKernel((const void*)hyb_fwd, dim3(grid), dim3(NWAVES * 64), params, LDS_BYTES, stream);
        if (e != hipSuccess) fprintf(stderr, "kernel_launch: cooperative launch failed: %s (grid %d)\n", hipGetErrorString(e), grid);
    } else {
        for (int p = 0; p < N_PHASES; ++p) { a.ph_lo = p; a.ph_hi = p + 1; hipLaunchKernelGGL(hyb_fwd, dim3(grid), dim3(NWAVES * 64), LDS_BYTES, stream, a); }
    }
}
```

Measured before the change: 1.478 ms.

## Warp-specialize delta scan and defer weight transposes into layer-0 scan phase

The delta scan is split so waves 0-3 do the MFMA state updates while waves 4-7 stage the next chunk's data into LDS and finalize the previous chunk's gated RMSNorm output, with double-buffered output tiles and a prefetched readiness flag. K/Q layouts in the prep ring are permuted (kperm) so the scan can use wide bf16x8 LDS fragment loads. Most of the bf16 weight transposes (everything except the layer-0 input projection) move out of the prologue into idle non-scan blocks during layer 0's scan phase. Probe macros for duplicated phases are also added but are off by default. The risk is more register pressure and complexity, and the deferred transposes may compete with the gMLP and prep work.

```diff
diff --git a/kernel.hip b/kernel.hip
--- a/kernel.hip
+++ b/kernel.hip
@@ -261,7 +261,7 @@
 constexpr int CW_BAR = 4096;
 constexpr int CW_FLAG = 16384;
 static_assert((CW_FLAG + 2 * 32 * 32 * 16) * 4 <= (int)CTL_BYTES, "ctl words");
-constexpr int RING_BYTES = 131072, MISC_OFF = RING_BYTES + 320, LDS_BYTES = 147456;
+constexpr int RING_BYTES = 131072, LDS_BYTES = 147456, CTL_OFF = LDS_BYTES - 1024, MISC_OFF = CTL_OFF + 320;
 
 #define GAS __attribute__((address_space(1)))
 #define LAS __attribute__((address_space(3)))
@@ -289,6 +289,8 @@
 __device__ __forceinline__ v2u pk4(f32x4 v) { v2u r; r.x = pk2(v[0], v[1]); r.y = pk2(v[2], v[3]); return r; }
 __device__ __forceinline__ v2u pk4n(f32x4 v) { v2u r; r.x = pk2(-v[0], -v[1]); r.y = pk2(-v[2], -v[3]); return r; }
 #define MFMA16(a, b, c) __builtin_amdgcn_mfma_f32_16x16x32_bf16((a), (b), (c), 0, 0, 0)
+__device__ __forceinline__ int kperm(int c) { const int cc = c & 31; return (c & ~31) + 8 * ((cc & 15) >> 2) + 4 * (cc >> 4) + (cc & 3); }
+__device__ __forceinline__ void st8_wt(__amdgpu_buffer_rsrc_t r, unsigned off, v2u v) { __builtin_amdgcn_raw_buffer_store_b64(v, r, (int)off, 0, 16); }
 __device__ __forceinline__ void st16_wt(__amdgpu_buffer_rsrc_t r, unsigned off, v4u v) { __builtin_amdgcn_raw_buffer_store_b128(v, r, (int)off, 0, 16); }
 
 #define XB_TMO      128
@@ -377,11 +379,11 @@
         *(GAS v4u*)(WT + (size_t)(drow0 + n) * K + k0 + 8 * c) = o; }
     LDS_WAIT(); asm volatile("" ::: "memory");
 }
-__device__ __forceinline__ void p0_prologue(Frame& F) {
+__device__ __forceinline__ void p0_weights(Frame& F, const bool late, const int gw, const int NGW) {
     LAS float* scr = (LAS float*)(F.lds + F.wave * 16384);
-    const int gw = F.vcu * NWAVES + F.wave, NGW = F.G * NWAVES;
     constexpr int I_IN = (D / 64) * (NPROJ / 32), I_OUT = (D / 64) * (D / 32), I_GU = (D / 64) * (NGU / 32), I_DN = (DFF / 64) * (D / 32), I_L = I_IN + I_OUT + I_GU + I_DN;
-    for (int it = gw; it < DEPTH * I_L; it += NGW) {
+    const int lo = late ? I_IN : 0, hi = late ? DEPTH * I_L : I_IN;
+    for (int it = lo + gw; it < hi; it += NGW) {
         const int l = it / I_L; int r = it % I_L; const LayerW w = layer_w(F.A->ws, l);
         if (r < I_IN) { const int nb = r % (NPROJ / 32), kb = r / (NPROJ / 32); const int nd = nb * 32, ns = nd + (nd >= 2048 ? 8 : 0);
             p0_transpose_item(F.A->in[2] + (size_t)l * D * IN_DIM, D, IN_DIM, kb * 64, ns, w.win, nd, F.A->in[1] + l * D, scr, F.lane); continue; } r -= I_IN;
@@ -393,6 +395,10 @@
         { const int nb = r % (D / 32), kb = r / (D / 32);
             p0_transpose_item(F.A->in[15] + (size_t)l * DFF * D, DFF, D, kb * 64, nb * 32, w.wdn, nb * 32, nullptr, scr, F.lane); }
     }
+}
+__device__ __forceinline__ void p0_prologue(Frame& F) {
+    const int gw = F.vcu * NWAVES + F.wave, NGW = F.G * NWAVES;
+    p0_weights(F, false, gw, NGW);
     const int gt = F.vcu * (NWAVES * 64) + F.tid, NGT = F.G * NWAVES * 64;
     for (int i = gt; i < DEPTH * 16 * D; i += NGT) { const int l = i / (16 * D), j = (i / D) & 15, k = i % D;
         const float v = j < 8 ? F.A->in[2][(size_t)l * D * IN_DIM + (size_t)k * IN_DIM + 2048 + j] * F.A->in[1][l * D + k] : 0.f;
@@ -441,7 +447,7 @@
 }
 
 constexpr int PK_KB = 0, PK_QB = 17408, PK_VT = 34816, PK_KT = 69632, PK_AF = 104448, PK_TD = 121856, PK_GC = 124928, PK_QKT = 132096;
-constexpr int SC_W = 0, SC_Q = 17408, SC_K = 34816, SC_QK = 53248, SC_O = 62464;
+constexpr int SC_W = 0, SC_Q = 18432, SC_K = 36864, SC_QK = 57344, SC_O = 67584, SC_OSZ = 33792, SC_OG = SC_O + 2 * SC_OSZ;
 
 __device__ __forceinline__ void delta_prep_item(Frame& F, int l, int b, int h, int n, unsigned char* slot, gu32* flag) {
     const __amdgpu_buffer_rsrc_t srs = __builtin_amdgcn_make_buffer_rsrc(slot, 0, SLOT_BYTES, 0x00020000);
@@ -485,10 +491,11 @@
         } else if (XX == 1) {
 #pragma unroll
             for (int i = 0; i < 8; ++i) { const int c = 8 * w + i; *(LAS unsigned*)(L + PK_KB + c * 272 + ch * 2) = pk2(y0[i], y1[i]); }
-            { v4u kg; kg.x = pk2(y0[0] * ek[0], y0[1] * ek[1]); kg.y = pk2(y0[2] * ek[2], y0[3] * ek[3]); kg.z = pk2(y0[4] * ek[4], y0[5] * ek[5]); kg.w = pk2(y0[6] * ek[6], y0[7] * ek[7]);
-              st16_wt(srs, SL_KGT + ((ch) * 64 + 8 * w) * 2, kg);
-              kg.x = pk2(y1[0] * ek[0], y1[1] * ek[1]); kg.y = pk2(y1[2] * ek[2], y1[3] * ek[3]); kg.z = pk2(y1[4] * ek[4], y1[5] * ek[5]); kg.w = pk2(y1[6] * ek[6], y1[7] * ek[7]);
-              st16_wt(srs, SL_KGT + ((ch + 1) * 64 + 8 * w) * 2, kg); }
+            { const int pa = kperm(8 * w), pb = kperm(8 * w + 4);
+              st8_wt(srs, SL_KGT + ((ch) * 64 + pa) * 2, (v2u){pk2(y0[0] * ek[0], y0[1] * ek[1]), pk2(y0[2] * ek[2], y0[3] * ek[3])});
+              st8_wt(srs, SL_KGT + ((ch) * 64 + pb) * 2, (v2u){pk2(y0[4] * ek[4], y0[5] * ek[5]), pk2(y0[6] * ek[6], y0[7] * ek[7])});
+              st8_wt(srs, SL_KGT + ((ch + 1) * 64 + pa) * 2, (v2u){pk2(y1[0] * ek[0], y1[1] * ek[1]), pk2(y1[2] * ek[2], y1[3] * ek[3])});
+              st8_wt(srs, SL_KGT + ((ch + 1) * 64 + pb) * 2, (v2u){pk2(y1[4] * ek[4], y1[5] * ek[5]), pk2(y1[6] * ek[6], y1[7] * ek[7])}); }
             LAS float* kt = (LAS float*)(L + PK_KT + ch * 272 + 8 * w * 4);
             *(LAS f32x4*)kt = (f32x4){y0[0] * be[0] * eg[0], y0[1] * be[1] * eg[1], y0[2] * be[2] * eg[2], y0[3] * be[3] * eg[3]};
             *(LAS f32x4*)(kt + 4) = (f32x4){y0[4] * be[4] * eg[4], y0[5] * be[5] * eg[5], y0[6] * be[6] * eg[6], y0[7] * be[7] * eg[7]};
@@ -542,7 +549,7 @@
 #pragma unroll
                 for (int r = 0; r < 4; ++r) { const int s = 16 * sb + 4 * fq + r; v[r] = (c >= s) ? acc[r] * __expf(fminf(gcc - GC[s], 0.f)) : 0.f; }
                 o = pk4(v); }
-            *(LAS v2u*)(L + PK_QKT + c * 144 + (16 * sb + 4 * fq) * 2) = o; } }
+            *(LAS v2u*)(L + PK_QKT + c * 144 + (32 * (sb >> 1) + 8 * fq + 4 * (sb & 1)) * 2) = o; } }
 #endif
     LDS_WAIT(); __syncthreads();
 #ifndef SK_D
@@ -567,7 +574,7 @@
             X3 = MFMA16(a3a, x01, X3); X3 = MFMA16(a3b, mk8(pk4(X2), z2), X3); X3 = MFMA16(td[3], mk8(pk4(X3), z2), X3);
             if (isU) { LAS unsigned char* up = L + PK_VT + col * 272 + 4 * fq * 2;
                 *(LAS v2u*)(up) = pk4(X0); *(LAS v2u*)(up + 32) = pk4(X1); *(LAS v2u*)(up + 64) = pk4(X2); *(LAS v2u*)(up + 96) = pk4(X3); }
-            else { LAS unsigned char* wp = L + PK_KB + (4 * fq) * 272 + col * 2;
+            else { LAS unsigned char* wp = L + PK_KB + (4 * fq) * 272 + kperm(col) * 2;
 #pragma unroll
                 for (int r = 0; r < 4; ++r) { *(LAS unsigned short*)(wp + (r) * 272) = (unsigned short)(pk2(-X0[r], 0.f) & 0xffffu); *(LAS unsigned short*)(wp + (16 + r) * 272) = (unsigned short)(pk2(-X1[r], 0.f) & 0xffffu);
                     *(LAS unsigned short*)(wp + (32 + r) * 272) = (unsigned short)(pk2(-X2[r], 0.f) & 0xffffu); *(LAS unsigned short*)(wp + (48 + r) * 272) = (unsigned short)(pk2(-X3[r], 0.f) & 0xffffu); } }
@@ -578,8 +585,8 @@
 #pragma unroll
     for (int i = 0; i < 2; ++i) { const int idx = tid + 512 * i, row = idx >> 4, c16 = idx & 15;
         st16_wt(srs, SL_WN + row * 256 + c16 * 16, *(const LAS v4u*)(L + PK_KB + row * 272 + c16 * 16));
-        const v4u q = *(const LAS v4u*)(L + PK_QB + row * 272 + c16 * 16); const float e = __expf(GC[row]);
-        st16_wt(srs, SL_QG + row * 256 + c16 * 16, (v4u){pk2(bf_lo(q.x) * e, bf_hi(q.x) * e), pk2(bf_lo(q.y) * e, bf_hi(q.y) * e), pk2(bf_lo(q.z) * e, bf_hi(q.z) * e), pk2(bf_lo(q.w) * e, bf_hi(q.w) * e)}); }
+        const LAS unsigned char* qp = L + PK_QB + row * 272 + (32 * (c16 >> 2) + 4 * (c16 & 3)) * 2; const v2u qa = *(const LAS v2u*)qp, qb = *(const LAS v2u*)(qp + 32); const float e = __expf(GC[row]);
+        st16_wt(srs, SL_QG + row * 256 + c16 * 16, (v4u){pk2(bf_lo(qa.x) * e, bf_hi(qa.x) * e), pk2(bf_lo(qa.y) * e, bf_hi(qa.y) * e), pk2(bf_lo(qb.x) * e, bf_hi(qb.x) * e), pk2(bf_lo(qb.y) * e, bf_hi(qb.y) * e)}); }
 #pragma unroll
     for (int i = 0; i < 2; ++i) { const int idx = tid + 512 * i, row = idx >> 3, c16 = idx & 7; st16_wt(srs, SL_UT + row * 128 + c16 * 16, *(const LAS v4u*)(L + PK_VT + row * 272 + c16 * 16)); }
     { const int row = tid >> 3, c16 = tid & 7; st16_wt(srs, SL_QK + row * 128 + c16 * 16, *(const LAS v4u*)(L + PK_QKT + row * 144 + c16 * 16)); }
@@ -588,92 +595,153 @@
     if (tid == 0) __hip_atomic_store(flag, 1u, RLX_AGENT);
 }
 
-__device__ __forceinline__ void scan_wait(gu32* flag, gu32* tmo) {
+__device__ __forceinline__ void scan_spin(gu32* flag, gu32* tmo) {
     unsigned sp = 0;
     while ((unsigned)__builtin_amdgcn_readfirstlane(__hip_atomic_load(flag, RLX_AGENT)) == 0u) {
-        __builtin_amdgcn_s_sleep(2);
+        __builtin_amdgcn_s_sleep(1);
         if ((++sp & 1023u) == 0u) { if (__hip_atomic_load(tmo, RLX_AGENT) != 0u) break; if (sp > (1u << 22)) { __hip_atomic_store(tmo, 1u, RLX_AGENT); break; } } }
-    __builtin_amdgcn_fence(__ATOMIC_ACQUIRE, "agent");
-    asm volatile("s_waitcnt vmcnt(0)" ::: "memory");
-}
-struct ScanPre { v4u w[2], q[2], k[2], qk, z0, z1; v2u u[4]; float dl; };
-__device__ __forceinline__ void scan_load(ScanPre& P, const unsigned char* slot, const bf16* zrow, int tid, int w, int fr, int fq) {
-#pragma unroll
-    for (int i = 0; i < 2; ++i) { const int idx = tid + 512 * i;
-        P.w[i] = *(const GAS v4u*)(slot + SL_WN + idx * 16); P.q[i] = *(const GAS v4u*)(slot + SL_QG + idx * 16); P.k[i] = *(const GAS v4u*)(slot + SL_KGT + idx * 16); }
-    P.qk = *(const GAS v4u*)(slot + SL_QK + tid * 16);
-#pragma unroll
-    for (int m = 0; m < 4; ++m) P.u[m] = *(const GAS v2u*)(slot + SL_UT + ((16 * w + fr) * 64 + 16 * m + 4 * fq) * 2);
-    P.dl = *(const GAS float*)(slot + SL_MISC);
-    P.z0 = *(const GAS v4u*)zrow; P.z1 = *(const GAS v4u*)(zrow + 8);
-}
+}
+#define AS_F4(x) __builtin_bit_cast(f32x4, (x))
+#define AS_U4(x) __builtin_bit_cast(v4u, (x))
+template <int BASE>
+__device__ __forceinline__ void io_load(v4u (&R)[22], const unsigned char* slot, const bf16* zrow, int it) {
+    const __amdgpu_buffer_rsrc_t r = __builtin_amdgcn_make_buffer_rsrc((void*)slot, 0, SLOT_BYTES, 0x00020000);
+#pragma unroll
+    for (int i = 0; i < 4; ++i) { const int idx = it + 256 * i;
+        R[BASE + i] = __builtin_amdgcn_raw_buffer_load_b128(r, SL_WN + idx * 16, 0, 16); R[BASE + 4 + i] = __builtin_amdgcn_raw_buffer_load_b128(r, SL_QG + idx * 16, 0, 16); R[BASE + 8 + i] = __builtin_amdgcn_raw_buffer_load_b128(r, SL_KGT + idx * 16, 0, 16); }
+#pragma unroll
+    for (int i = 0; i < 2; ++i) R[BASE + 12 + i] = __builtin_amdgcn_raw_buffer_load_b128(r, SL_QK + (it + 256 * i) * 16, 0, 16);
+#pragma unroll
+    for (int i = 0; i < 4; ++i) R[BASE + 14 + i] = *(const GAS v4u*)(zrow + 8 * i);
+}
+template <int BASE>
+__device__ __forceinline__ void io_stage(const v4u (&R)[22], LAS unsigned char* L, int it) {
+#pragma unroll
+    for (int i = 0; i < 4; ++i) { const int idx = it + 256 * i;
+        *(LAS v4u*)(L + SC_W + (idx >> 4) * 288 + (idx & 15) * 16) = R[BASE + i]; *(LAS v4u*)(L + SC_Q + (idx >> 4) * 288 + (idx & 15) * 16) = R[BASE + 4 + i];
+        *(LAS v4u*)(L + SC_K + (idx >> 3) * 160 + (idx & 7) * 16) = R[BASE + 8 + i]; }
+#pragma unroll
+    for (int i = 0; i < 2; ++i) { const int idx = it + 256 * i; *(LAS v4u*)(L + SC_QK + (idx >> 3) * 160 + (idx & 7) * 16) = R[BASE + 12 + i]; }
+}
+template <bool WRITE>
+__device__ __forceinline__ void io_finalize(LAS unsigned char* L, int otile, const v4u (&R)[22], bf16* zp, int it) {
+    const int seg = it & 3, row = it >> 2; const LAS float* orow = (const LAS float*)(L + SC_O + otile * SC_OSZ) + row * 132 + 32 * seg; const LAS f32x4* og = (const LAS f32x4*)(L + SC_OG) + 8 * seg;
+    f32x4 v[8]; float s = 0.f;
+#pragma unroll
+    for (int j = 0; j < 8; ++j) { v[j] = *(const LAS f32x4*)(orow + 4 * j); s += (v[j].x * v[j].x + v[j].y * v[j].y) + (v[j].z * v[j].z + v[j].w * v[j].w); }
+    s += __shfl_xor(s, 1); s += __shfl_xor(s, 2);
+    const float rs = 1.0f / sqrtf(s * (1.0f / 128.0f) + 1e-6f);
+#pragma unroll
+    for (int i = 0; i < 4; ++i) { const v4u z = R[18 + i]; const unsigned zz[4] = {z.x, z.y, z.z, z.w}; unsigned oo[4];
+#pragma unroll
+        for (int j = 0; j < 4; ++j) { const f32x4 vv = v[2 * i + (j >> 1)], g4 = og[2 * i + (j >> 1)]; const int c0 = (2 * j) & 3; oo[j] = pk2(vv[c0] * rs * g4[c0] * bf_lo(zz[j]), vv[c0 + 1] * rs * g4[c0 + 1] * bf_hi(zz[j])); }
+        if (WRITE) *(GAS v4u*)(zp + 8 * i) = (v4u){oo[0], oo[1], oo[2], oo[3]};
+        else asm volatile("" :: "v"(oo[0]), "v"(oo[1]), "v"(oo[2]), "v"(oo[3])); }
+}
+template <bool WRITE, int BASE>
+__device__ __forceinline__ void scan_step(Frame& F, int n, v4u (&R)[22], unsigned& fnext, gu32* flags, gu32* tmo, const unsigned char* slot0, bf16* ocat, int b, int h) {
+    LAS unsigned char* L = F.lds; const int w = F.wave;
+    int lane_ = F.lane; asm volatile("" : "+v"(lane_)); const int lane = lane_, fr = lane & 15, fq = lane >> 4, it = (w - 4) * 64 + lane;
+    if (w >= 4) { io_stage<BASE>(R, L, it); if (n + 1 < NCH && w == 4 && fnext == 0u) scan_spin(flags + (n + 1) * 16, tmo); }
+    LDS_WAIT(); __builtin_amdgcn_s_barrier(); asm volatile("" ::: "memory");
+    if (w >= 4) {
+        bf16* zrow = ocat + (size_t)(b * T + (it >> 2)) * D + h * 128 + 32 * (it & 3);
+        v4u zc[4];
+#pragma unroll
+        for (int i = 0; i < 4; ++i) zc[i] = R[BASE + 14 + i];
+        if (n + 1 < NCH) io_load<BASE>(R, slot0 + (size_t)(n + 1) * SLOT_BYTES, zrow + (size_t)(n + 1) * CH * D, it);
+        if (w == 4 && n + 2 < NCH) fnext = __hip_atomic_load(flags + (n + 2) * 16, RLX_AGENT);
+        if (n > 0) io_finalize<WRITE>(L, (n - 1) & 1, R, zrow + (size_t)(n - 1) * CH * D, it);
+#pragma unroll
+        for (int i = 0; i < 4; ++i) R[18 + i] = zc[i];
+    } else {
+        f32x4 vn[4][2], o[4][2];
+#pragma unroll
+        for (int m = 0; m < 4; ++m)
+#pragma unroll
+            for (int nf = 0; nf < 2; ++nf) { const v4u uu = R[16 + 2 * nf + (m >> 1)]; const unsigned ux = (m & 1) ? uu.z : uu.x, uy = (m & 1) ? uu.w : uu.y; vn[m][nf] = (f32x4){bf_lo(ux), bf_hi(ux), bf_lo(uy), bf_hi(uy)}; o[m][nf] = (f32x4){0.f, 0.f, 0.f, 0.f}; }
+        const float dl = __uint_as_float(R[20].x);
+        bf16x8 Sb[4][2];
+#pragma unroll
+        for (int ks = 0; ks < 4; ++ks)
+#pragma unroll
+            for (int nf = 0; nf < 2; ++nf) Sb[ks][nf] = mk8(pk4(AS_F4(R[2 * (2 * ks) + nf])), pk4(AS_F4(R[2 * (2 * ks + 1) + nf])));
+        if (n + 1 < NCH) { const __amdgpu_buffer_rsrc_t r = __builtin_amdgcn_make_buffer_rsrc((void*)(slot0 + (size_t)(n + 1) * SLOT_BYTES), 0, SLOT_BYTES, 0x00020000);
+#pragma unroll
+            for (int nf = 0; nf < 2; ++nf)
+#pragma unroll
+                for (int mp = 0; mp < 2; ++mp) { const v2u u0 = __builtin_amdgcn_raw_buffer_load_b64(r, SL_UT + ((32 * w + 16 * nf + fr) * 64 + 16 * (2 * mp) + 4 * fq) * 2, 0, 16), u1 = __builtin_amdgcn_raw_buffer_load_b64(r, SL_UT + ((32 * w + 16 * nf + fr) * 64 + 16 * (2 * mp + 1) + 4 * fq) * 2, 0, 16);
+                    R[16 + 2 * nf + mp] = (v4u){u0.x, u0.y, u1.x, u1.y}; }
+            R[20].x = __builtin_amdgcn_raw_buffer_load_b32(r, SL_MISC, 0, 16); }
+#define SB_() __builtin_amdgcn_sched_barrier(0)
+#define LDF272(dst, base, m0) do { _Pragma("unroll") for (int ks = 0; ks < 4; ++ks) dst[ks] = *(const LAS bf16x8*)(L + (base) + (16 * (m0) + fr) * 288 + (32 * ks + 8 * fq) * 2); } while (0)
+#define LDF144(dst, base, r0) do { _Pragma("unroll") for (int mm = 0; mm < 2; ++mm) _Pragma("unroll") for (int kc = 0; kc < 2; ++kc) dst[mm * 2 + kc] = *(const LAS bf16x8*)(L + (base) + (16 * ((r0) + mm) + fr) * 160 + (32 * kc + 8 * fq) * 2); } while (0)
+#define MM4(acc, fr_) do { _Pragma("unroll") for (int ks = 0; ks < 4; ++ks) { acc[0] = MFMA16(fr_[ks], Sb[ks][0], acc[0]); acc[1] = MFMA16(fr_[ks], Sb[ks][1], acc[1]); } } while (0)
+#define MM22(a0, a1, fr_) do { _Pragma("unroll") for (int kc = 0; kc < 2; ++kc) { a0[0] = MFMA16(fr_[kc], Vb[kc][0], a0[0]); a0[1] = MFMA16(fr_[kc], Vb[kc][1], a0[1]); a1[0] = MFMA16(fr_[2 + kc], Vb[kc][0], a1[0]); a1[1] = MFMA16(fr_[2 + kc], Vb[kc][1], a1[1]); } } while (0)
+#define MMS(f0, fr_) do { _Pragma("unroll") for (int ff = 0; ff < 2; ++ff) _Pragma("unroll") for (int nf = 0; nf < 2; ++nf) { f32x4 a_ = AS_F4(R[2 * ((f0) + ff) + nf]) * dl; _Pragma("unroll") for (int kc = 0; kc < 2; ++kc) a_ = MFMA16(fr_[2 * ff + kc], Vb[kc][nf], a_); R[2 * ((f0) + ff) + nf] = AS_U4(a_); } } while (0)
+        bf16x8 fa[4], fb[4];
+        LDF272(fa, SC_W, 0); LDF272(fb, SC_W, 1); SB_();
+        MM4(vn[0], fa); SB_(); LDF272(fa, SC_W, 2); SB_();
+        MM4(vn[1], fb); SB_(); LDF272(fb, SC_W, 3); SB_();
+        MM4(vn[2], fa); SB_(); LDF272(fa, SC_Q, 0); SB_();
+        MM4(vn[3], fb); SB_(); LDF272(fb, SC_Q, 1); SB_();
+        MM4(o[0], fa); SB_(); LDF272(fa, SC_Q, 2); SB_();
+        MM4(o[1], fb); SB_(); LDF272(fb, SC_Q, 3); SB_();
+        MM4(o[2], fa); SB_(); LDF144(fa, SC_QK, 0); SB_();
+        MM4(o[3], fb); SB_(); LDF144(fb, SC_QK, 2);
+        bf16x8 Vb[2][2];
+#pragma unroll
+        for (int kc = 0; kc < 2; ++kc)
+#pragma unroll
+            for (int nf = 0; nf < 2; ++nf) Vb[kc][nf] = mk8(pk4(vn[2 * kc][nf]), pk4(vn[2 * kc + 1][nf]));
+        SB_();
+        MM22(o[0], o[1], fa); SB_(); LDF144(fa, SC_K, 0); SB_();
+        MM22(o[2], o[3], fb); SB_(); LDF144(fb, SC_K, 2); SB_();
+        MMS(0, fa); SB_(); LDF144(fa, SC_K, 4); SB_();
+        MMS(2, fb); SB_(); LDF144(fb, SC_K, 6); SB_();
+        MMS(4, fa); SB_();
+        MMS(6, fb); SB_();
+#undef SB_
+#undef LDF272
+#undef LDF144
+#undef MM4
+#undef MM22
+#undef MMS
+        LAS float* ot = (LAS float*)(L + SC_O + (n & 1) * SC_OSZ);
+#pragma unroll
+        for (int m = 0; m < 4; ++m)
+#pragma unroll
+            for (int nf = 0; nf < 2; ++nf)
+#pragma unroll
+                for (int r = 0; r < 4; ++r) ot[(16 * m + 4 * fq + r) * 132 + 32 * w + 16 * nf + fr] = o[m][nf][r];
+    }
+    LDS_WAIT(); __builtin_amdgcn_s_barrier(); asm volatile("" ::: "memory");
+}
+template <bool WRITE>
 __device__ __forceinline__ void delta_scan(Frame& F, int l, int bh) {
-    const int b = bh >> 2, h = bh & 3; LAS unsigned char* L = F.lds; const int w = F.wave;
-    bf16* ocat = (bf16*)(F.A->ws + WS_OCAT); const float* ong = F.A->in[6] + l * 128;
+    const int b = bh >> 2, h = bh & 3; const int w = F.wave;
+    bf16* ocat = (bf16*)(F.A->ws + WS_OCAT);
     gu32* flags = (gu32*)(F.A->ws + WS_CTL) + CW_FLAG + (size_t)((l * 32 + bh) * 32) * 16; gu32* tmo = (gu32*)(F.A->ws + WS_CTL) + CW_BAR + XB_TMO;
     const unsigned char* slot0 = F.A->ws + WS_RING + (size_t)(bh * NCH) * SLOT_BYTES;
-    f32x4 S[8];
-#pragma unroll
-    for (int f = 0; f < 8; ++f) S[f] = (f32x4){0.f, 0.f, 0.f, 0.f};
-    ScanPre P;
-    { int lane_ = F.lane; asm volatile("" : "+v"(lane_)); const int lane = lane_, tid = w * 64 + lane, fr = lane & 15, fq = lane >> 4;
-      if (w == 0) scan_wait(flags, tmo);
+    v4u R[22]; unsigned fnext = 0u;
+#pragma unroll
+    for (int i = 0; i < 22; ++i) R[i] = (v4u){0u, 0u, 0u, 0u};
+    { int lane_ = F.lane; asm volatile("" : "+v"(lane_)); const int lane = lane_, tid = w * 64 + lane, fr = lane & 15, fq = lane >> 4, it = tid - 256;
+      if (tid < 128) ((LAS float*)(F.lds + SC_OG))[tid] = F.A->in[6][l * 128 + tid];
+      if (w == 4) scan_spin(flags, tmo);
       __syncthreads();
-      scan_load(P, slot0, ocat + (size_t)(b * T + (tid >> 3)) * D + h * 128 + 16 * (tid & 7), tid, w, fr, fq); }
+      if (w >= 4) { bf16* zrow = ocat + (size_t)(b * T + (it >> 2)) * D + h * 128 + 32 * (it & 3); io_load<0>(R, slot0, zrow, it); }
+      else { const __amdgpu_buffer_rsrc_t r = __builtin_amdgcn_make_buffer_rsrc((void*)slot0, 0, SLOT_BYTES, 0x00020000);
+#pragma unroll
+          for (int nf = 0; nf < 2; ++nf)
+#pragma unroll
+              for (int mp = 0; mp < 2; ++mp) { const v2u u0 = __builtin_amdgcn_raw_buffer_load_b64(r, SL_UT + ((32 * w + 16 * nf + fr) * 64 + 16 * (2 * mp) + 4 * fq) * 2, 0, 16), u1 = __builtin_amdgcn_raw_buffer_load_b64(r, SL_UT + ((32 * w + 16 * nf + fr) * 64 + 16 * (2 * mp + 1) + 4 * fq) * 2, 0, 16);
+                  R[16 + 2 * nf + mp] = (v4u){u0.x, u0.y, u1.x, u1.y}; }
+          R[20].x = __builtin_amdgcn_raw_buffer_load_b32(r, SL_MISC, 0, 16); } }
 #pragma unroll 1
-    for (int n = 0; n < NCH; ++n) {
-        int lane_ = F.lane; asm volatile("" : "+v"(lane_)); const int lane = lane_, tid = w * 64 + lane, fr = lane & 15, fq = lane >> 4;
-#pragma unroll
-        for (int i = 0; i < 2; ++i) { const int idx = tid + 512 * i;
-            *(LAS v4u*)(L + SC_W + (idx >> 4) * 272 + (idx & 15) * 16) = P.w[i]; *(LAS v4u*)(L + SC_Q + (idx >> 4) * 272 + (idx & 15) * 16) = P.q[i];
-            *(LAS v4u*)(L + SC_K + (idx >> 3) * 144 + (idx & 7) * 16) = P.k[i]; }
-        *(LAS v4u*)(L + SC_QK + (tid >> 3) * 144 + (tid & 7) * 16) = P.qk;
-        f32x4 vn[4], o[4];
-#pragma unroll
-        for (int m = 0; m < 4; ++m) { vn[m] = (f32x4){bf_lo(P.u[m].x), bf_hi(P.u[m].x), bf_lo(P.u[m].y), bf_hi(P.u[m].y)}; o[m] = (f32x4){0.f, 0.f, 0.f, 0.f}; }
-        const float dl = P.dl; const v4u zc0 = P.z0, zc1 = P.z1;
-        if (n + 1 < NCH && w == 0) scan_wait(flags + (n + 1) * 16, tmo);
-        LDS_WAIT(); __syncthreads();
-        if (n + 1 < NCH) scan_load(P, slot0 + (size_t)(n + 1) * SLOT_BYTES, ocat + (size_t)(b * T + (n + 1) * CH + (tid >> 3)) * D + h * 128 + 16 * (tid & 7), tid, w, fr, fq);
-        bf16x8 Sb[4];
-#pragma unroll
-        for (int ks = 0; ks < 4; ++ks) Sb[ks] = mk8(pk4(S[2 * ks]), pk4(S[2 * ks + 1]));
-#pragma unroll
-        for (int m = 0; m < 4; ++m)
-#pragma unroll
-            for (int ks = 0; ks < 4; ++ks) { const LAS unsigned char* p = L + (16 * m + fr) * 272 + (32 * ks + 4 * fq) * 2;
-                vn[m] = MFMA16(mk8(*(const LAS v2u*)(p + SC_W), *(const LAS v2u*)(p + SC_W + 32)), Sb[ks], vn[m]);
-                o[m] = MFMA16(mk8(*(const LAS v2u*)(p + SC_Q), *(const LAS v2u*)(p + SC_Q + 32)), Sb[ks], o[m]); }
-        bf16x8 Vb[2];
-#pragma unroll
-        for (int kc = 0; kc < 2; ++kc) Vb[kc] = mk8(pk4(vn[2 * kc]), pk4(vn[2 * kc + 1]));
-#pragma unroll
-        for (int m = 0; m < 4; ++m)
-#pragma unroll
-            for (int kc = 0; kc < 2; ++kc) { const LAS unsigned char* p = L + SC_QK + (16 * m + fr) * 144 + (32 * kc + 4 * fq) * 2; o[m] = MFMA16(mk8(*(const LAS v2u*)p, *(const LAS v2u*)(p + 32)), Vb[kc], o[m]); }
-#pragma unroll
-        for (int f = 0; f < 8; ++f) { S[f] = S[f] * dl;
-#pragma unroll
-            for (int kc = 0; kc < 2; ++kc) { const LAS unsigned char* p = L + SC_K + (16 * f + fr) * 144 + (32 * kc + 4 * fq) * 2; S[f] = MFMA16(mk8(*(const LAS v2u*)p, *(const LAS v2u*)(p + 32)), Vb[kc], S[f]); } }
-#pragma unroll
-        for (int m = 0; m < 4; ++m)
-#pragma unroll
-            for (int r = 0; r < 4; ++r) ((LAS float*)(L + SC_O))[(16 * m + 4 * fq + r) * 132 + 16 * w + fr] = o[m][r];
-        LDS_WAIT(); __syncthreads();
-        {
-            const int row = tid >> 3, seg = tid & 7; const LAS float* orow = (const LAS float*)(L + SC_O) + row * 132 + 16 * seg;
-            f32x4 v[4]; float s = 0.f;
-#pragma unroll
-            for (int j = 0; j < 4; ++j) { v[j] = *(const LAS f32x4*)(orow + 4 * j); s += (v[j].x * v[j].x + v[j].y * v[j].y) + (v[j].z * v[j].z + v[j].w * v[j].w); }
-            s += __shfl_xor(s, 1); s += __shfl_xor(s, 2); s += __shfl_xor(s, 4);
-            const float rs = 1.0f / sqrtf(s * (1.0f / 128.0f) + 1e-6f);
-            bf16* zp = ocat + (size_t)(b * T + n * CH + row) * D + h * 128 + 16 * seg;
-            const unsigned zz[8] = {zc0.x, zc0.y, zc0.z, zc0.w, zc1.x, zc1.y, zc1.z, zc1.w}; unsigned oo[8];
-#pragma unroll
-            for (int j = 0; j < 8; ++j) { const int e = 16 * seg + 2 * j; const float a = v[j >> 1][(2 * j) & 3] * rs * ong[e] * bf_lo(zz[j]); const float c = v[j >> 1][(2 * j + 1) & 3] * rs * ong[e + 1] * bf_hi(zz[j]); oo[j] = pk2(a, c); }
-            *(GAS v4u*)zp = (v4u){oo[0], oo[1], oo[2], oo[3]}; *(GAS v4u*)(zp + 8) = (v4u){oo[4], oo[5], oo[6], oo[7]};
-        }
-    }
+    for (int n = 0; n < NCH; ++n) scan_step<WRITE, 0>(F, n, R, fnext, flags, tmo, slot0, ocat, b, h);
+    { int lane_ = F.lane; asm volatile("" : "+v"(lane_)); const int it = (w - 4) * 64 + lane_;
+      if (w >= 4) io_finalize<WRITE>(F.lds, (NCH - 1) & 1, R, ocat + (size_t)(b * T + (NCH - 1) * CH + (it >> 2)) * D + h * 128 + 32 * (it & 3), it); }
     __syncthreads();
 }
 
@@ -727,7 +795,7 @@
     F.A = (const CAS Args*)__builtin_amdgcn_kernarg_segment_ptr();
     gu32* ctl = (gu32*)(args.ws + WS_CTL);
     volatile LAS unsigned* MISC = (volatile LAS unsigned*)(F.lds + MISC_OFF);
-    for (int u = F.tid; u < 1024 / 4; u += NWAVES * 64) ((LAS unsigned*)(F.lds + RING_BYTES))[u] = 0u;
+    for (int u = F.tid; u < 1024 / 4; u += NWAVES * 64) ((LAS unsigned*)(F.lds + CTL_OFF))[u] = 0u;
     __syncthreads();
     const int lo = args.ph_lo, hi = args.ph_hi;
     const bool multi = (hi - lo) > 1;
@@ -748,7 +816,11 @@
 #ifndef NO_G1
             { pg8::Gemm g{(bf16*)WSP(WS_HB), layer_w(F.A->ws, l).win, M, NPROJ, D}; pg8::StaticOrder S; S.init(M, NPROJ, F.G, (int)blockIdx.x);
               pg8::EpiProj E{(bf16*)WSP(WS_QKV), (bf16*)WSP(WS_OCAT), (bf16*)WSP(WS_VG), (const float*)WSP(WS_SSQ)};
-              pg8::gemm_phase<pg8::EpiProj, pg8::StaticOrder, true, true>(F.lds, g, S, E, wave0); }
+              pg8::gemm_phase<pg8::EpiProj, pg8::StaticOrder, true, true>(F.lds, g, S, E, wave0);
+#ifdef PROBE_G1X2
+              pg8::gemm_phase<pg8::EpiProj, pg8::StaticOrder, true, true>(F.lds, g, S, E, wave0);
+#endif
+            }
 #endif
 #ifndef NO_BA
             RELAUNDER();
@@ -759,7 +831,10 @@
             RELAUNDER();
             if ((int)blockIdx.x < 32) {
 #ifndef NO_DELTA
-                delta_scan(F, l, (int)blockIdx.x);
+#ifdef PROBE_SCAN2
+                delta_scan<false>(F, l, (int)blockIdx.x);
+#endif
+                delta_scan<true>(F, l, (int)blockIdx.x);
 #endif
             } else { const int p = (int)blockIdx.x - 32, np = F.G - 32;
 #ifndef NO_DELTA
@@ -771,6 +846,7 @@
 #pragma unroll 1
                 for (int it = p; it < 512; it += np) gmlp_item(F, l, it);
 #endif
+                if (l == 0) { __syncthreads(); p0_weights(F, true, p * NWAVES + F.wave, np * NWAVES); }
             }
         } SEAM(pb + 1);
         if (IN(pb + 2)) {
@@ -787,6 +863,9 @@
             pg8::Gemm g{(bf16*)WSP(WS_HB), layer_w(F.A->ws, l).wgu, M, NGU, D}; pg8::StaticOrder S; S.init(M, NGU, F.G, (int)blockIdx.x);
             pg8::EpiSwiglu E{(bf16*)WSP(WS_HID), (const float*)WSP(WS_SSQ)};
             pg8::gemm_phase<pg8::EpiSwiglu, pg8::StaticOrder, true, true>(F.lds, g, S, E, wave0);
+#ifdef PROBE_G3X2
+            pg8::gemm_phase<pg8::EpiSwiglu, pg8::StaticOrder, true, true>(F.lds, g, S, E, wave0);
+#endif
 #endif
         } SEAM(pb + 3);
         if (IN(pb + 4)) {
```

Measured after the change: 1.368 ms. 7.4% less time.
